# Optimization experiments

Hardware: AMD Instinct MI355X
Metric: run time of the kernel (lower is better)

## Reference

```python
"""One inference step of a 1-layer hybrid decoder: parallel mLSTM + GLA token mixers merged by per-channel sigmoid gates,
inside a macaron pair of half-step SwiGLU FFNs, RMSNorm pre-norm, final RMSNorm.

Inputs:
  x_prompt (BATCH, SEQ, D_MODEL)          new sequences, positions 0..SEQ-1 (zero initial state)
  x_sample (DEC_BATCH, DEC_SEQ, D_MODEL)  new tokens of running sequences at positions PAST_LEN..PAST_LEN+DEC_SEQ-1
  state_conv    (DEPTH, DEC_BATCH, CONV_W-1, M_WIDTH)         last pre-conv mLSTM q/k input rows
  state_mlstm_C (DEPTH, DEC_BATCH, M_HEADS, M_HEAD_DIM, M_HEAD_DIM) stabilised matrix memory (v-dim, k-dim)
  state_mlstm_n (DEPTH, DEC_BATCH, M_HEADS, M_HEAD_DIM)       stabilised normaliser vector
  state_mlstm_m (DEPTH, DEC_BATCH, M_HEADS)                   running-max stabiliser
  state_gla_S   (DEPTH, DEC_BATCH, G_HEADS, G_DK, G_DV)       GLA recurrent state
  followed by the weights (leading DEPTH axis).
Output tuple:
  (y_prompt (BATCH,SEQ,D_MODEL), y_sample (DEC_BATCH,DEC_SEQ,D_MODEL),
   conv_p, C_p, n_p, m_p, S_p   -- prompt final states, same layouts as the state inputs with BATCH in place of DEC_BATCH,
   conv_s, C_s, n_s, m_s, S_s)  -- sample updated states, same layouts as the state inputs.
"""
import jax, jax.numpy as jnp
from jax import lax

D_MODEL = 1024
BATCH = 8
SEQ = 2048
DEPTH = 1
DEC_BATCH = 128
DEC_SEQ = 8

M_HEADS = 4
M_HEAD_DIM = D_MODEL // M_HEADS
M_WIDTH = M_HEADS * M_HEAD_DIM
CONV_W = 4
G_HEADS = 4
G_DK = D_MODEL // (2 * G_HEADS)
G_DV = D_MODEL // G_HEADS
G_KW = G_HEADS * G_DK
G_VW = G_HEADS * G_DV
G_RANK = 16
G_TAU = 16.0
D_FF = 2816
CHUNK = 64
EPS = 1e-6


IN_SPLITS = (M_WIDTH, M_WIDTH, M_WIDTH, 2 * M_HEADS, G_KW, G_KW, G_VW, G_VW, G_RANK, D_MODEL, D_MODEL)
IN_WIDTH = 3 * M_WIDTH + 2 * M_HEADS + 2 * G_KW + 2 * G_VW + G_RANK + 2 * D_MODEL


def _rmsnorm(x, g):
    xf = x.astype(jnp.float32)
    y = xf * lax.rsqrt(jnp.mean(xf * xf, axis=-1, keepdims=True) + EPS)
    return (y * g.astype(jnp.float32)).astype(x.dtype)


def _head_norm(h, g, dtype):
    y = h * lax.rsqrt(jnp.mean(h * h, axis=-1, keepdims=True) + EPS)
    B, H, T, d = h.shape
    y = y.transpose(0, 2, 1, 3).reshape(B, T, H * d)
    return (y * g.astype(jnp.float32)).astype(dtype)


def _swiglu(h, w_up, w_down):
    a, g = jnp.split(h @ w_up, 2, axis=-1)
    return (jax.nn.silu(g) * a) @ w_down


def _causal_conv(u, buf, w, b):
    full = jnp.concatenate([buf.astype(u.dtype), u], axis=1)
    T = u.shape[1]
    y = b
    for j in range(CONV_W):
        y = y + full[:, j:j + T] * w[j]
    return y, full[:, full.shape[1] - (CONV_W - 1):]


def _chunk_len(T):
    return CHUNK if T % CHUNK == 0 else T


def _to_chunks(a, L):
    B, H, T = a.shape[:3]
    a = a.reshape(B, H, T // L, L, *a.shape[3:])
    return jnp.moveaxis(a, 2, 0)


def _mlstm_scan(q, k, v, ig, lf, C0, n0, m0):
    """Exact per-token stabilised mLSTM recurrence in chunkwise-parallel form.
    q,k,v: (B,H,T,d); ig (input-gate pre-act), lf (log forget): (B,H,T);
    C0: (B,H,d,d) [v-dim, k-dim], n0: (B,H,d), m0: (B,H). All float32."""
    B, H, T, d = q.shape
    L = _chunk_len(T)
    xs = tuple(_to_chunks(a, L) for a in (q, k, v, ig, lf))
    causal = jnp.tril(jnp.ones((L, L), dtype=bool))

    def step(carry, inp):
        C, n, m = carry
        qb, kb, vb, ib, fb = inp
        b = jnp.cumsum(fb, axis=-1)
        m_t = b + jnp.maximum(m[..., None], lax.cummax(ib - b, axis=2))
        inter = jnp.exp(b + m[..., None] - m_t)
        logD = b[..., :, None] - b[..., None, :] + ib[..., None, :] - m_t[..., :, None]
        Dm = jnp.exp(jnp.where(causal, logD, -jnp.inf))
        s = jnp.einsum('bhtd,bhsd->bhts', qb, kb) * Dm
        num = inter[..., None] * jnp.einsum('bhtd,bhed->bhte', qb, C) + jnp.einsum('bhts,bhse->bhte', s, vb)
        den = inter * jnp.einsum('bhtd,bhd->bht', qb, n) + jnp.sum(s, axis=-1)
        h = num / jnp.maximum(jnp.abs(den), jnp.exp(-m_t))[..., None]
        m_L = m_t[..., -1]
        w = jnp.exp(b[..., -1:] - b + ib - m_L[..., None])
        decay = jnp.exp(b[..., -1] + m - m_L)
        C_new = decay[..., None, None] * C + jnp.einsum('bhs,bhse,bhsd->bhed', w, vb, kb)
        n_new = decay[..., None] * n + jnp.einsum('bhs,bhsd->bhd', w, kb)
        return (C_new, n_new, m_L), h

    (C, n, m), hc = lax.scan(step, (C0, n0, m0), xs)
    h = jnp.moveaxis(hc, 0, 2).reshape(B, H, T, d)
    return h, C, n, m


def _gla_scan(q, k, v, la, S0):
    """Exact per-token GLA recurrence S_t = diag(a_t) S_{t-1} + k_t^T v_t, o_t = q_t S_t, chunked.
    q,k,la: (B,H,T,dk); v: (B,H,T,dv); S0: (B,H,dk,dv). All float32."""
    B, H, T, _ = q.shape
    dv = v.shape[-1]
    L = _chunk_len(T)
    xs = tuple(_to_chunks(a, L) for a in (q, k, v, la))
    causal = jnp.tril(jnp.ones((L, L), dtype=bool))[:, :, None]

    def step(S, inp):
        qb, kb, vb, ab = inp
        A = jnp.cumsum(ab, axis=2)
        inter = jnp.einsum('bhtd,bhde->bhte', qb * jnp.exp(A), S)
        diff = jnp.where(causal, A[:, :, :, None, :] - A[:, :, None, :, :], -jnp.inf)
        att = jnp.einsum('bhtd,bhtsd,bhsd->bhts', qb, jnp.exp(diff), kb)
        o = inter + jnp.einsum('bhts,bhse->bhte', att, vb)
        A_L = A[:, :, -1]
        S_new = jnp.exp(A_L)[..., None] * S + jnp.einsum('bhsd,bhse->bhde', kb * jnp.exp(A_L[:, :, None] - A), vb)
        return S_new, o

    S, oc = lax.scan(step, S0, xs)
    o = jnp.moveaxis(oc, 0, 2).reshape(B, H, T, dv)
    return o, S


def _mixer(h, conv_buf, C0, n0, m0, S0, W, l):
    B, T, _ = h.shape
    dt = h.dtype
    f32 = jnp.float32
    proj = h @ W['w_in'][l]
    idx, acc = [], 0
    for wdt in IN_SPLITS[:-1]:
        acc += wdt
        idx.append(acc)
    u_m, v_m, o_m, if_m, q_g, k_g, v_g, r_g, a_g, g_a, g_b = jnp.split(proj, idx, axis=-1)

    c, conv_new = _causal_conv(u_m, conv_buf, W['conv_w'][l], W['conv_b'][l])
    ch = jax.nn.silu(c).reshape(B, T, M_HEADS, M_HEAD_DIM)
    q = jnp.einsum('bthd,hde->bhte', ch, W['w_mq'][l]).astype(f32)
    k = (jnp.einsum('bthd,hde->bhte', ch, W['w_mk'][l]) * (M_HEAD_DIM ** -0.5)).astype(f32)
    v = v_m.reshape(B, T, M_HEADS, M_HEAD_DIM).transpose(0, 2, 1, 3).astype(f32)
    gates = (if_m.reshape(B, T, 2, M_HEADS) + W['b_if'][l]).astype(f32)
    ig = gates[:, :, 0].transpose(0, 2, 1)
    lf = jax.nn.log_sigmoid(gates[:, :, 1]).transpose(0, 2, 1)
    hm, C, n, m = _mlstm_scan(q, k, v, ig, lf, C0.astype(f32), n0.astype(f32), m0.astype(f32))
    hm = jax.nn.sigmoid(o_m) * _head_norm(hm, W['g_mhead'][l], dt)

    qg = (q_g.reshape(B, T, G_HEADS, G_DK).transpose(0, 2, 1, 3) * (G_DK ** -0.5)).astype(f32)
    kg = k_g.reshape(B, T, G_HEADS, G_DK).transpose(0, 2, 1, 3).astype(f32)
    vg = v_g.reshape(B, T, G_HEADS, G_DV).transpose(0, 2, 1, 3).astype(f32)
    la = jax.nn.log_sigmoid((a_g @ W['w_a2'][l] + W['b_a'][l]).astype(f32)) / G_TAU
    la = la.reshape(B, T, G_HEADS, G_DK).transpose(0, 2, 1, 3)
    og, S = _gla_scan(qg, kg, vg, la, S0.astype(f32))
    og = jax.nn.silu(r_g) * _head_norm(og, W['g_ghead'][l], dt)

    y = jax.nn.sigmoid(g_a) * (hm @ W['w_pa'][l]) + jax.nn.sigmoid(g_b) * (og @ W['w_pb'][l])
    out = y @ W['w_o'][l]
    return out, conv_new.astype(dt), C.astype(dt), n.astype(dt), m.astype(dt), S.astype(dt)


def _trunk(x, st_conv, st_C, st_n, st_m, st_S, W):
    convs, Cs, ns, ms, Ss = [], [], [], [], []
    for l in range(DEPTH):
        x = x + 0.5 * _swiglu(_rmsnorm(x, W['g_ffn1'][l]), W['w_ffn1_up'][l], W['w_ffn1_down'][l])
        mix, cv, C, n, m, S = _mixer(_rmsnorm(x, W['g_mix'][l]), st_conv[l], st_C[l], st_n[l], st_m[l], st_S[l], W, l)
        x = x + mix
        x = x + 0.5 * _swiglu(_rmsnorm(x, W['g_ffn2'][l]), W['w_ffn2_up'][l], W['w_ffn2_down'][l])
        convs.append(cv); Cs.append(C); ns.append(n); ms.append(m); Ss.append(S)
    y = _rmsnorm(x, W['g_final'])
    return y, jnp.stack(convs), jnp.stack(Cs), jnp.stack(ns), jnp.stack(ms), jnp.stack(Ss)


def setup_inputs(seed: int = 0) -> dict:
    key = jax.random.key(seed)
    ks = iter(jax.random.split(key, 40))
    nrm = lambda shape, s: jax.random.normal(next(ks), shape, jnp.float32) * s
    gain = lambda shape: 1.0 + nrm(shape, 0.05)
    f_bias = jnp.linspace(3.0, 6.0, M_HEADS, dtype=jnp.float32)
    b_if = jnp.stack([nrm((DEPTH, M_HEADS), 0.1), f_bias + nrm((DEPTH, M_HEADS), 0.1)], axis=1)
    return {
        "x_prompt": nrm((BATCH, SEQ, D_MODEL), 1.0),
        "x_sample": nrm((DEC_BATCH, DEC_SEQ, D_MODEL), 1.0),
        "state_conv": nrm((DEPTH, DEC_BATCH, CONV_W - 1, M_WIDTH), 1.0),
        "state_mlstm_C": nrm((DEPTH, DEC_BATCH, M_HEADS, M_HEAD_DIM, M_HEAD_DIM), 0.1),
        "state_mlstm_n": nrm((DEPTH, DEC_BATCH, M_HEADS, M_HEAD_DIM), 0.1),
        "state_mlstm_m": nrm((DEPTH, DEC_BATCH, M_HEADS), 1.0),
        "state_gla_S": nrm((DEPTH, DEC_BATCH, G_HEADS, G_DK, G_DV), 0.1),
        "g_ffn1": gain((DEPTH, D_MODEL)),
        "w_ffn1_up": nrm((DEPTH, D_MODEL, 2 * D_FF), D_MODEL ** -0.5),
        "w_ffn1_down": nrm((DEPTH, D_FF, D_MODEL), D_FF ** -0.5),
        "g_mix": gain((DEPTH, D_MODEL)),
        "w_in": nrm((DEPTH, D_MODEL, IN_WIDTH), D_MODEL ** -0.5),
        "conv_w": nrm((DEPTH, CONV_W, M_WIDTH), CONV_W ** -0.5),
        "conv_b": nrm((DEPTH, M_WIDTH), 0.02),
        "w_mq": nrm((DEPTH, M_HEADS, M_HEAD_DIM, M_HEAD_DIM), M_HEAD_DIM ** -0.5),
        "w_mk": nrm((DEPTH, M_HEADS, M_HEAD_DIM, M_HEAD_DIM), M_HEAD_DIM ** -0.5),
        "b_if": b_if,
        "g_mhead": gain((DEPTH, M_WIDTH)),
        "w_a2": nrm((DEPTH, G_RANK, G_KW), G_RANK ** -0.5),
        "b_a": nrm((DEPTH, G_KW), 0.1),
        "g_ghead": gain((DEPTH, G_VW)),
        "w_pa": nrm((DEPTH, M_WIDTH, D_MODEL), M_WIDTH ** -0.5),
        "w_pb": nrm((DEPTH, G_VW, D_MODEL), G_VW ** -0.5),
        "w_o": nrm((DEPTH, D_MODEL, D_MODEL), D_MODEL ** -0.5),
        "g_ffn2": gain((DEPTH, D_MODEL)),
        "w_ffn2_up": nrm((DEPTH, D_MODEL, 2 * D_FF), D_MODEL ** -0.5),
        "w_ffn2_down": nrm((DEPTH, D_FF, D_MODEL), D_FF ** -0.5),
        "g_final": gain((D_MODEL,)),
    }


def reference(x_prompt, x_sample, state_conv, state_mlstm_C, state_mlstm_n, state_mlstm_m, state_gla_S,
              g_ffn1, w_ffn1_up, w_ffn1_down, g_mix, w_in, conv_w, conv_b, w_mq, w_mk, b_if, g_mhead,
              w_a2, b_a, g_ghead, w_pa, w_pb, w_o, g_ffn2, w_ffn2_up, w_ffn2_down, g_final):
    W = {
        'g_ffn1': g_ffn1, 'w_ffn1_up': w_ffn1_up, 'w_ffn1_down': w_ffn1_down, 'g_mix': g_mix,
        'w_in': w_in, 'conv_w': conv_w, 'conv_b': conv_b, 'w_mq': w_mq, 'w_mk': w_mk, 'b_if': b_if,
        'g_mhead': g_mhead, 'w_a2': w_a2, 'b_a': b_a, 'g_ghead': g_ghead, 'w_pa': w_pa, 'w_pb': w_pb,
        'w_o': w_o, 'g_ffn2': g_ffn2, 'w_ffn2_up': w_ffn2_up, 'w_ffn2_down': w_ffn2_down, 'g_final': g_final,
    }
    B = x_prompt.shape[0]
    dt = x_prompt.dtype
    z_conv = jnp.zeros((DEPTH, B, CONV_W - 1, M_WIDTH), dt)
    z_C = jnp.zeros((DEPTH, B, M_HEADS, M_HEAD_DIM, M_HEAD_DIM), dt)
    z_n = jnp.zeros((DEPTH, B, M_HEADS, M_HEAD_DIM), dt)
    z_m = jnp.zeros((DEPTH, B, M_HEADS), dt)
    z_S = jnp.zeros((DEPTH, B, G_HEADS, G_DK, G_DV), dt)
    y_prompt, conv_p, C_p, n_p, m_p, S_p = _trunk(x_prompt, z_conv, z_C, z_n, z_m, z_S, W)
    y_sample, conv_s, C_s, n_s, m_s, S_s = _trunk(x_sample, state_conv, state_mlstm_C, state_mlstm_n,
                                                  state_mlstm_m, state_gla_S, W)
    return (y_prompt, y_sample, conv_p, C_p, n_p, m_p, S_p, conv_s, C_s, n_s, m_s, S_s)
```

## Files before the change

kernel.hip:

```cpp
#include <hip/hip_runtime.h>
#include <cstdio>
#include <cstdint>
#include <hip/hip_cooperative_groups.h>
namespace cg = cooperative_groups;
namespace mk {
#define LAS __attribute__((address_space(3)))
#define GAS __attribute__((address_space(1)))
typedef unsigned short bf16_t;
typedef short bf16x8 __attribute__((ext_vector_type(8)));
typedef float f32x4 __attribute__((ext_vector_type(4)));
typedef float f32x2 __attribute__((ext_vector_type(2)));
typedef unsigned u32x4 __attribute__((ext_vector_type(4)));
typedef unsigned u32x2 __attribute__((ext_vector_type(2)));

constexpr int D = 1024, FF = 2816, T_P = 16384, T_S = 1024, T = T_P + T_S, SEQ = 2048, NB = 8, DEC_B = 128, DEC_T = 8;
constexpr int NH = 4, HD = 256, GDK = 128, GDV = 256, GKW = 512, INW = 8216;
constexpr int NWAVES = 8, NTHR = 512;
constexpr float EPS = 1e-6f;
constexpr int NCH_P = T_P / 64;
constexpr int NGRP = T / 64;

__device__ __forceinline__ unsigned f2bf(float f) { unsigned u = __builtin_bit_cast(unsigned, f); return (u + 0x7fffu + ((u >> 16) & 1u)) >> 16; }
__device__ __forceinline__ unsigned pk2(float lo, float hi) { return f2bf(lo) | (f2bf(hi) << 16); }
__device__ __forceinline__ float bf2f(unsigned short b) { return __builtin_bit_cast(float, (unsigned)b << 16); }
__device__ __forceinline__ float bflo(unsigned w) { return __builtin_bit_cast(float, w << 16); }
__device__ __forceinline__ float bfhi(unsigned w) { return __builtin_bit_cast(float, w & 0xffff0000u); }
__device__ __forceinline__ float sigmoid_(float x) { return 1.f / (1.f + __expf(-x)); }
__device__ __forceinline__ float silu_(float x) { return x / (1.f + __expf(-x)); }
__device__ __forceinline__ float logsigmoid_(float x) { return fminf(x, 0.f) - log1pf(expf(-fabsf(x))); }
__device__ __forceinline__ float wave_sum(float v) {
#pragma unroll
    for (int o = 1; o < 64; o <<= 1) v += __shfl_xor(v, o);
    return v;
}

#define XB_TMO      128
#define XB_XCNT(j)  (256  + 64 * (j))
#define XB_XSUB(j)  (1280 + 64 * (j))
#define XB_XGEN(j)  (2304 + 64 * (j))
#define XB_TOP      3328
#define XB_TOPGEN   3392
#define XCD_BAR_WORDS 3456
#define XB_SPIN_CAP (1u << 18)
__device__ __forceinline__ unsigned xb_ld(unsigned* p)              { return __hip_atomic_load(p, __ATOMIC_RELAXED, __HIP_MEMORY_SCOPE_AGENT); }
__device__ __forceinline__ unsigned xb_add(unsigned* p, unsigned v) { return __hip_atomic_fetch_add(p, v, __ATOMIC_RELAXED, __HIP_MEMORY_SCOPE_AGENT); }
__device__ __forceinline__ unsigned xb_xcc_id() { return (unsigned)__builtin_amdgcn_s_getreg((3 << 11) | 20) & 0xFu; }
#define XB_SPIN(cond, bar) do { unsigned _sp = 0; while (cond) { __builtin_amdgcn_s_sleep(1); \
    if ((++_sp & 255u) == 0u) { if (xb_ld(&(bar)[XB_TMO])) break; if (_sp > XB_SPIN_CAP) { atomicAdd(&(bar)[XB_TMO], 1u); break; } } } } while (0)
struct XcdBarrier { unsigned* bar; unsigned x; volatile LAS unsigned* st; };
__device__ __forceinline__ XcdBarrier xcd_barrier_post(unsigned* bar, volatile LAS unsigned* st) {
    XcdBarrier b; b.bar = bar; b.x = xb_xcc_id(); b.st = st;
    if (threadIdx.x == 0) (void)xb_add(&bar[XB_XCNT(b.x)], 1u);
    return b;
}
__device__ __forceinline__ void xcd_barrier_complete(unsigned* bar, unsigned x, unsigned& nloc, unsigned& nx) {
    const unsigned G = gridDim.x * gridDim.y * gridDim.z;
    unsigned sum, cnt, mine, sp = 0u;
    for (;;) {
        sum = 0u; cnt = 0u; mine = 0u;
#pragma unroll
        for (unsigned j = 0; j < 16; ++j) { const unsigned c = xb_ld(&bar[XB_XCNT(j)]); sum += c; cnt += (c > 0u) ? 1u : 0u; mine = (j == x) ? c : mine; }
        if (sum == G) break;
        __builtin_amdgcn_s_sleep(1);
        if ((++sp & 255u) == 0u) { if (xb_ld(&bar[XB_TMO])) break; if (sp > XB_SPIN_CAP) { atomicAdd(&bar[XB_TMO], 1u); break; } }
    }
    nloc = mine > 0u ? mine : 1u; nx = cnt > 0u ? cnt : 1u;
}
__device__ __forceinline__ void xcd_barrier(const XcdBarrier& b) {
    asm volatile("s_waitcnt vmcnt(0)" ::: "memory");
    __syncthreads();
    if (threadIdx.x == 0) {
        unsigned* bar = b.bar;
        __builtin_amdgcn_s_waitcnt(0);
        unsigned nloc = b.st[0], nx = b.st[1];
        if (nloc == 0u) { xcd_barrier_complete(bar, b.x, nloc, nx); b.st[0] = nloc; b.st[1] = nx; }
        const unsigned old = xb_add(&bar[XB_XSUB(b.x)], 1u);
        const unsigned gen = old / nloc;
        if (old + 1u == (gen + 1u) * nloc) {
            __builtin_amdgcn_fence(__ATOMIC_RELEASE, "agent");
            asm volatile("s_waitcnt vmcnt(0)" ::: "memory");
            const unsigned og = xb_add(&bar[XB_TOP], 1u);
            const unsigned tg = og / nx;
            if (og + 1u == (tg + 1u) * nx) xb_add(&bar[XB_TOPGEN], 1u);
            else XB_SPIN(xb_ld(&bar[XB_TOPGEN]) == tg, bar);
            __builtin_amdgcn_fence(__ATOMIC_ACQUIRE, "agent");
            xb_add(&bar[XB_XGEN(b.x)], 1u);
            asm volatile("s_waitcnt vmcnt(0)" ::: "memory");
        } else {
            XB_SPIN(xb_ld(&bar[XB_XGEN(b.x)]) == gen, bar);
            __builtin_amdgcn_fence(__ATOMIC_ACQUIRE, "agent");
            asm volatile("s_waitcnt vmcnt(0)" ::: "memory");
        }
    }
    __syncthreads();
}

namespace pg8 {
constexpr int BM = 256, BK = 64, HALF = 128, HTB = HALF * BK * 2, STAGE_BYTES = 8 * HTB, NXCD = 8, WGM = 8;
__host__ __device__ __forceinline__ int lds_byte(int r, int c) { const int st = (r >> 4) * 2 + (c >> 5), rr = r & 15, cc = c & 31, ob = rr * 64 + cc * 2; return st * 1024 + (ob ^ (((ob >> 9) & 1) << 5)); }
__host__ __device__ __forceinline__ void stage_rc(int b, int& R, int& C) { const int st = b / 1024, sb = b % 1024, swz = sb ^ (((sb >> 9) & 1) << 5); R = (st >> 1) * 16 + swz / 64; C = (st & 1) * 32 + (swz % 64) / 2; }
__host__ __device__ __forceinline__ int perm32(int rho) { const int n = rho >> 4, i = rho & 15; return 8 * (i >> 2) + 4 * n + (i & 3); }

struct Unit { int pm, pn, seg, z; };
struct Gemm { const bf16_t* A0; const bf16_t* B0; const bf16_t* A1; const bf16_t* B1; int lda, ldb, K, zA, zB; };
struct Sched {
    int nM0, nN0, nM1, nN1, n0, ntot, G, c;
    __device__ void init(int nM0_, int nN0_, int nz0, int nM1_, int nN1_, int nz1, int G_, int c_) { nM0 = nM0_; nN0 = nN0_; nM1 = nM1_; nN1 = nN1_; n0 = nM0 * nN0 * nz0; ntot = n0 + nM1 * nN1 * nz1; G = G_; c = c_; }
    __device__ bool next(int i, Unit& u) const {
        int L = i * G + c; if (L >= ntot) return false;
        int nM = nM0, nN = nN0; u.seg = 0; if (L >= n0) { L -= n0; nM = nM1; nN = nN1; u.seg = 1; }
        const int nwg = nM * nN; u.z = L / nwg; int wgid = L - u.z * nwg;
        { const int q = nwg / NXCD, r = nwg % NXCD, xcd = wgid % NXCD, off = wgid / NXCD; wgid = (xcd < r ? xcd * (q + 1) : r * (q + 1) + (xcd - r) * q) + off; }
        const int nig = WGM * nN, gid = wgid / nig, fm = gid * WGM, gsz = (nM - fm) < WGM ? (nM - fm) : WGM;
        u.pm = fm + ((wgid % nig) % gsz); u.pn = (wgid % nig) / gsz; return true;
    }
};
template <class Epi>
__device__ __forceinline__ void gemm_phase(LAS unsigned char* lds, const Gemm g, const Sched& S, const Epi& E) {
    int tid_ = threadIdx.x; asm volatile("" : "+v"(tid_));
    const int tid = tid_, wid = __builtin_amdgcn_readfirstlane(tid >> 6), lane = tid & 63, wr = wid >> 2, wc = wid & 3, fr = lane & 15, fq = lane >> 4;
    int K_ = g.K; asm volatile("" : "+s"(K_));
    const int K = K_, nt = K / BK;
    unsigned voffA[2], voffB[2];
#pragma unroll
    for (int i = 0; i < 2; ++i) { int R, C; stage_rc(tid * 16 + i * 8192, R, C); const int Rb = (R & ~31) + perm32(R & 31);
        voffA[i] = (unsigned)(R * g.lda + C) * 2u; voffB[i] = (unsigned)(Rb * g.ldb + C) * 2u; }
    const size_t kstep = (size_t)(BK * 2);
    const size_t hstepA = (size_t)HALF * g.lda * 2, hstepB = (size_t)HALF * g.ldb * 2;
    const unsigned ldsw = (unsigned)wid * 1024u;
    const int aoff = lds_byte(wr * 64 + fr, fq * 8), boff = lds_byte(wc * 32 + fr, fq * 8);
#define PG8_SA(b, h) (((b) * 2 + (h)) * HTB)
#define PG8_SB(b, h) ((4 + (b) * 2 + (h)) * HTB)
#define PG8_STAGE(bufoff, gbase, voff) do { _Pragma("unroll") for (int _i = 0; _i < 2; ++_i) \
        __builtin_amdgcn_global_load_lds((const unsigned*)((const char*)(gbase) + (voff)[_i]), (LAS unsigned*)(lds + (bufoff) + ldsw + _i * 8192), 16, 0, 0); } while (0)
#define PG8_LDA(dst, b, h) do { _Pragma("unroll") for (int m = 0; m < 4; ++m) _Pragma("unroll") for (int k = 0; k < 2; ++k) dst[m][k] = *(const LAS bf16x8*)(lds + PG8_SA(b, h) + aoff + m * 2048 + k * 1024); } while (0)
#define PG8_LDB(dst, b, h) do { _Pragma("unroll") for (int n = 0; n < 2; ++n) _Pragma("unroll") for (int k = 0; k < 2; ++k) dst[n][k] = *(const LAS bf16x8*)(lds + PG8_SB(b, h) + boff + n * 2048 + k * 1024); } while (0)
#define PG8_MMA(ai, bj, At, Bt) do { __builtin_amdgcn_s_setprio(1); _Pragma("unroll") for (int m = 0; m < 4; ++m) _Pragma("unroll") for (int n = 0; n < 2; ++n) _Pragma("unroll") for (int k = 0; k < 2; ++k) \
        acc[ai][bj][m][n] = __builtin_amdgcn_mfma_f32_16x16x32_bf16(Bt[n][k], At[m][k], acc[ai][bj][m][n], 0, 0, 0); __builtin_amdgcn_s_setprio(0); } while (0)
#define PG8_WAIT_V(n) asm volatile("s_waitcnt vmcnt(" #n ")" ::: "memory")
#define PG8_WAIT_L(n) asm volatile("s_waitcnt lgkmcnt(" #n ")" ::: "memory")
#define PG8_BAR __builtin_amdgcn_s_barrier()
#define PG8_SCHED __builtin_amdgcn_sched_barrier(0)
#define PG8_ABASE(u) ((const char*)((u).seg ? g.A1 : g.A0) + ((size_t)(u).z * g.zA) * 2 + (size_t)(u).pm * 2 * hstepA)
#define PG8_BBASE(u) ((const char*)((u).seg ? g.B1 : g.B0) + ((size_t)(u).z * g.zB) * 2 + (size_t)(u).pn * 2 * hstepB)
    Unit cur, nxt; int ui = 0;
    if (!S.next(0, cur)) return;
    f32x4 acc[2][2][4][2];
#pragma unroll
    for (int a = 0; a < 2; ++a)
#pragma unroll
        for (int b = 0; b < 2; ++b)
#pragma unroll
            for (int m = 0; m < 4; ++m)
#pragma unroll
                for (int n = 0; n < 2; ++n) acc[a][b][m][n] = (f32x4){0.f, 0.f, 0.f, 0.f};
    bf16x8 At[4][2], B0[2][2], B1[2][2];
    const char* cA = PG8_ABASE(cur); const char* cB = PG8_BBASE(cur);
    PG8_STAGE(PG8_SB(0, 0), cB, voffB); PG8_STAGE(PG8_SB(0, 1), cB + hstepB, voffB); PG8_STAGE(PG8_SA(0, 0), cA, voffA); PG8_STAGE(PG8_SA(0, 1), cA + hstepA, voffA);
    if (wr == 1) PG8_BAR;
    PG8_WAIT_V(2); PG8_BAR;
    PG8_STAGE(PG8_SB(1, 0), cB + kstep, voffB); PG8_STAGE(PG8_SA(1, 0), cA + kstep, voffA); PG8_STAGE(PG8_SB(1, 1), cB + hstepB + kstep, voffB);
    PG8_WAIT_V(6); PG8_BAR;
    for (;;) {
        const bool has_next = S.next(ui + 1, nxt);
        const char* nA = has_next ? PG8_ABASE(nxt) : cA; const char* nB = has_next ? PG8_BBASE(nxt) : cB;
#ifndef MK_KLOOP_PASSES
#define MK_KLOOP_PASSES 1
#endif
        _Pragma("nounroll") for (int pass_ = 0; pass_ < MK_KLOOP_PASSES; ++pass_) {
        const bool lastpass_ = pass_ == MK_KLOOP_PASSES - 1;
        for (int t = 0; t < nt; t += 2) {
            const bool last = (t == nt - 2);
            const char* a1 = cA + (size_t)(t + 1) * kstep;
            const char* a2 = last ? (lastpass_ ? nA : cA) : cA + (size_t)(t + 2) * kstep; const char* b2 = last ? (lastpass_ ? nB : cB) : cB + (size_t)(t + 2) * kstep;
            const char* a3 = a2 + kstep; const char* b3 = b2 + kstep;
            PG8_LDB(B0, 0, 0); PG8_LDB(B1, 0, 1); PG8_SCHED; PG8_LDA(At, 0, 0); PG8_STAGE(PG8_SA(1, 1), a1 + hstepA, voffA);
            PG8_WAIT_V(8); PG8_WAIT_L(0); PG8_BAR; PG8_MMA(0, 0, At, B0); PG8_MMA(0, 1, At, B1); PG8_BAR; PG8_SCHED;
            PG8_LDA(At, 0, 1); PG8_STAGE(PG8_SB(0, 0), b2, voffB); PG8_STAGE(PG8_SB(0, 1), b2 + hstepB, voffB); PG8_STAGE(PG8_SA(0, 0), a2, voffA);
            PG8_WAIT_V(8); PG8_WAIT_L(0); PG8_BAR; PG8_MMA(1, 0, At, B0); PG8_MMA(1, 1, At, B1); PG8_BAR; PG8_SCHED;
            PG8_LDB(B0, 1, 0); PG8_LDB(B1, 1, 1); PG8_SCHED; PG8_LDA(At, 1, 0); PG8_STAGE(PG8_SA(0, 1), a2 + hstepA, voffA);
            PG8_WAIT_V(8); PG8_WAIT_L(0); PG8_BAR; PG8_MMA(0, 0, At, B0); PG8_MMA(0, 1, At, B1); PG8_BAR; PG8_SCHED;
            PG8_LDA(At, 1, 1); PG8_STAGE(PG8_SB(1, 0), b3, voffB); PG8_STAGE(PG8_SB(1, 1), b3 + hstepB, voffB); PG8_STAGE(PG8_SA(1, 0), a3, voffA);
            PG8_WAIT_V(8); PG8_WAIT_L(0); PG8_BAR; PG8_MMA(1, 0, At, B0); PG8_MMA(1, 1, At, B1); PG8_BAR; PG8_SCHED;
        }
        if (!lastpass_) {
#pragma unroll
            for (int a = 0; a < 2; ++a)
#pragma unroll
                for (int b = 0; b < 2; ++b)
#pragma unroll
                    for (int m = 0; m < 4; ++m)
#pragma unroll
                        for (int n = 0; n < 2; ++n) acc[a][b][m][n] = (f32x4){0.f, 0.f, 0.f, 0.f}; }
        }
        if (wr == 0) PG8_BAR;
        if constexpr (Epi::NEEDS_RS) {
            if (tid < 256) { const float* q_ = E.SSQ + (size_t)((cur.seg ? cur.pn : cur.pm) * 256 + tid) * 16; const f32x4 a_ = *(const f32x4*)q_, b_ = *(const f32x4*)(q_ + 4), c_ = *(const f32x4*)(q_ + 8), d_ = *(const f32x4*)(q_ + 12);
                const float s_ = ((a_.x + a_.y) + (a_.z + a_.w)) + ((b_.x + b_.y) + (b_.z + b_.w)) + ((c_.x + c_.y) + (c_.z + c_.w)) + ((d_.x + d_.y) + (d_.z + d_.w));
                ((LAS float*)(lds + STAGE_BYTES))[tid] = 1.f / sqrtf(s_ * (1.f / 1024.f) + 1e-6f); }
            PG8_WAIT_L(0); PG8_BAR; asm volatile("" ::: "memory");
        }
        E(acc, cur, wr, wc, fr, fq, (const LAS float*)(lds + STAGE_BYTES));
        if (!has_next) break;
#pragma unroll
        for (int a = 0; a < 2; ++a)
#pragma unroll
            for (int b = 0; b < 2; ++b)
#pragma unroll
                for (int m = 0; m < 4; ++m)
#pragma unroll
                    for (int n = 0; n < 2; ++n) acc[a][b][m][n] = (f32x4){0.f, 0.f, 0.f, 0.f};
        cur = nxt; cA = nA; cB = nB; ++ui;
        if (wr == 1) PG8_BAR;
    }
    PG8_WAIT_V(0);
    PG8_BAR;
#undef PG8_SA
#undef PG8_SB
#undef PG8_STAGE
#undef PG8_LDA
#undef PG8_LDB
#undef PG8_MMA
#undef PG8_WAIT_V
#undef PG8_WAIT_L
#undef PG8_BAR
#undef PG8_SCHED
#undef PG8_ABASE
#undef PG8_BBASE
}
}
constexpr size_t MiB = 1u << 20;
constexpr size_t SZ_TD2 = (size_t)T * D * 2;
constexpr size_t WS_CTL = 0;
constexpr size_t WS_W = 1 * MiB;
constexpr size_t W_UP1 = WS_W, W_DN1 = W_UP1 + (size_t)2 * FF * D * 2, W_IN = W_DN1 + (size_t)D * FF * 2;
constexpr int NIN = 8448;
constexpr size_t W_QK = W_IN + (size_t)NIN * D * 2, W_PA = W_QK + (size_t)512 * D * 2, W_PB = W_PA + (size_t)D * D * 2, W_O = W_PB + (size_t)D * D * 2;
constexpr size_t W_UP2 = W_O + (size_t)D * D * 2, W_DN2 = W_UP2 + (size_t)2 * FF * D * 2, W_END = W_DN2 + (size_t)D * FF * 2;
static_assert(W_END <= 61 * MiB, "weights");
constexpr size_t WS_XBF = 61 * MiB;
constexpr size_t WS_MISC = WS_XBF + SZ_TD2;
constexpr size_t M_SSQ = WS_MISC;
constexpr size_t M_GATES = M_SSQ + (size_t)T * 16 * 4;
constexpr size_t M_SC = M_GATES + (size_t)T * 32 * 4;
constexpr size_t M_EAL = M_SC + (size_t)5 * NH * T * 4;
constexpr size_t M_DEN = M_EAL + (size_t)384 * GKW * 4;
constexpr size_t M_END = M_DEN + (size_t)T * 4 * 4;
static_assert(M_END <= WS_MISC + 6 * MiB, "misc");
constexpr size_t WS_ACT = WS_MISC + 6 * MiB;
constexpr size_t A_Q = WS_ACT, A_K = A_Q + SZ_TD2, A_QT = A_K + SZ_TD2;
constexpr size_t WS_SIG = WS_ACT + 94 * MiB;
constexpr size_t S_SIGO = WS_SIG, S_SILUR = S_SIGO + SZ_TD2, S_SIGA = S_SILUR + SZ_TD2, S_SIGB = S_SIGA + SZ_TD2;
constexpr size_t WS_VT = WS_SIG + 4 * SZ_TD2;
constexpr size_t WS_KT = WS_VT + 2 * SZ_TD2;
constexpr size_t WS_G = WS_KT + SZ_TD2;
constexpr size_t G_KT = WS_G, G_KTT = WS_G + SZ_TD2 / 2;
constexpr size_t WS_HN = WS_G + SZ_TD2;
constexpr size_t WS_END = WS_HN + SZ_TD2;
static_assert(A_QT + SZ_TD2 / 2 <= WS_SIG && WS_END <= 502 * MiB, "ws map");
constexpr size_t O_YP = 0, O_YS = 16777216, O_CONVP = 17825792, O_CP = 17850368, O_NP = 19947520, O_MP = 19955712, O_SP = 19955744, O_CONVS = 21004320, O_CS = 21397536, O_NS = 54951968, O_MS = 55083040, O_SS = 55083552, O_END = 71860768;
constexpr size_t DO_OG = 0;
constexpr size_t DO_U = O_CS * 4, DO_QG = DO_U + SZ_TD2, DO_KG = DO_QG + SZ_TD2 / 2, DO_CH = DO_KG + SZ_TD2 / 2;
static_assert(DO_CH + SZ_TD2 <= O_NS * 4, "d_out temporaries");

struct P {
    const float* in[28]; float* out; unsigned char* ws;
};
#define WSP(T_, off) ((T_*)(p.ws + (off)))
#define DOP(T_, off) ((T_*)((unsigned char*)p.out + (off)))

__device__ __forceinline__ int win_src(int n) {
    if (n < 1024) return n;
    if (n < 2048) return 2048 + (n - 1024);
    if (n < 2560) return 3080 + (n - 2048);
    if (n < 3072) return 3592 + (n - 2560);
    if (n < 4096) return 5128 + (n - 3072);
    if (n < 5120) return 6168 + (n - 4096);
    if (n < 6144) return 7192 + (n - 5120);
    if (n < 6400) { const int j = n - 6144; return j < 8 ? 3072 + j : (j < 24 ? 6152 + (j - 8) : -1); }
    if (n < 7424) return 1024 + (n - 6400);
    return 4104 + (n - 7424);
}
__device__ __forceinline__ int up_src(int n) { const int t = n >> 8, r = n & 255; return (r >> 7) * FF + t * 128 + (r & 127); }
template <int MAP>
__device__ __forceinline__ void p0_item(const float* W, int K, int N, const float* gk, float scale, bf16_t* WT, int dst_row0, int ndst, LAS float* scr, int item, int lane) {
    const int nblk = ndst / 32, kb = item / nblk, nb = item % nblk, k0 = 64 * kb, n0 = 32 * nb;
    const int nn = n0 + (lane & 31); const int src = MAP == 0 ? nn : (MAP == 1 ? up_src(nn) : win_src(nn));
    float v[32];
#pragma unroll
    for (int i = 0; i < 32; ++i) { const int kk = 2 * i + (lane >> 5); v[i] = src >= 0 ? W[(size_t)(k0 + kk) * N + src] : 0.f; }
#pragma unroll
    for (int i = 0; i < 32; ++i) scr[(2 * i + (lane >> 5)) * 33 + (lane & 31)] = v[i];
    asm volatile("s_waitcnt lgkmcnt(0)" ::: "memory");
    const int c = lane & 7;
    f32x4 g0 = {scale, scale, scale, scale}, g1 = g0;
    if (gk) { g0 = *(const f32x4*)(gk + k0 + 8 * c) * scale; g1 = *(const f32x4*)(gk + k0 + 8 * c + 4) * scale; }
#pragma unroll
    for (int j = 0; j < 4; ++j) { const int n = (lane >> 3) + 8 * j; const LAS float* s = scr + (8 * c) * 33 + n;
        u32x4 o; o.x = pk2(s[0 * 33] * g0[0], s[1 * 33] * g0[1]); o.y = pk2(s[2 * 33] * g0[2], s[3 * 33] * g0[3]); o.z = pk2(s[4 * 33] * g1[0], s[5 * 33] * g1[1]); o.w = pk2(s[6 * 33] * g1[2], s[7 * 33] * g1[3]);
        *(u32x4*)(WT + (size_t)(dst_row0 + n0 + n) * K + k0 + 8 * c) = o; }
    asm volatile("s_waitcnt lgkmcnt(0)" ::: "memory");
}
__device__ __forceinline__ void p0_prologue(const P& p, LAS unsigned char* lds, int gw, int NGW, int wave, int lane) {
    LAS float* scr = (LAS float*)(lds + wave * 16384);
    constexpr int I_UP = (D / 64) * (2 * FF / 32), I_DN = (FF / 64) * (D / 32), I_IN = (D / 64) * (NIN / 32), I_QK = (D / 64) * (256 / 32), I_SQ = (D / 64) * (D / 32);
    constexpr int NITEMS = 2 * I_UP + 2 * I_DN + I_IN + 2 * I_QK + 3 * I_SQ;
    for (int it = gw; it < NITEMS; it += NGW) {
        int r = it;
        if (r < I_IN) { p0_item<2>(p.in[11], D, INW, p.in[10], 1.f, WSP(bf16_t, W_IN), 0, NIN, scr, r, lane); continue; } r -= I_IN;
        if (r < I_UP) { p0_item<1>(p.in[8], D, 2 * FF, p.in[7], 1.f, WSP(bf16_t, W_UP1), 0, 2 * FF, scr, r, lane); continue; } r -= I_UP;
        if (r < I_UP) { p0_item<1>(p.in[25], D, 2 * FF, p.in[24], 1.f, WSP(bf16_t, W_UP2), 0, 2 * FF, scr, r, lane); continue; } r -= I_UP;
        if (r < I_DN) { p0_item<0>(p.in[9], FF, D, nullptr, 1.f, WSP(bf16_t, W_DN1), 0, D, scr, r, lane); continue; } r -= I_DN;
        if (r < I_DN) { p0_item<0>(p.in[26], FF, D, nullptr, 1.f, WSP(bf16_t, W_DN2), 0, D, scr, r, lane); continue; } r -= I_DN;
        if (r < I_QK) { p0_item<0>(p.in[14], D, 256, nullptr, 1.f, WSP(bf16_t, W_QK), 0, 256, scr, r, lane); continue; } r -= I_QK;
        if (r < I_QK) { p0_item<0>(p.in[15], D, 256, nullptr, 0.0625f, WSP(bf16_t, W_QK), 256, 256, scr, r, lane); continue; } r -= I_QK;
        if (r < I_SQ) { p0_item<0>(p.in[21], D, D, nullptr, 1.f, WSP(bf16_t, W_PA), 0, D, scr, r, lane); continue; } r -= I_SQ;
        if (r < I_SQ) { p0_item<0>(p.in[22], D, D, nullptr, 1.f, WSP(bf16_t, W_PB), 0, D, scr, r, lane); continue; } r -= I_SQ;
        p0_item<0>(p.in[23], D, D, nullptr, 1.f, WSP(bf16_t, W_O), 0, D, scr, r, lane);
    }
    bf16_t* XB = WSP(bf16_t, WS_XBF); float* SSQ = WSP(float, M_SSQ);
    for (int m0 = 2 * gw; m0 < T; m0 += 2 * NGW) {
        f32x4 v[2][4];
#pragma unroll
        for (int r = 0; r < 2; ++r) { const int m = m0 + r; const float* xrow = m < T_P ? p.in[0] + (size_t)m * D : p.in[1] + (size_t)(m - T_P) * D; const f32x4* xr = (const f32x4*)xrow + lane;
#pragma unroll
            for (int j = 0; j < 4; ++j) v[r][j] = xr[64 * j]; }
#pragma unroll
        for (int r = 0; r < 2; ++r) { const int m = m0 + r; float s = 0.f;
#pragma unroll
            for (int j = 0; j < 4; ++j) s += (v[r][j].x * v[r][j].x + v[r][j].y * v[r][j].y) + (v[r][j].z * v[r][j].z + v[r][j].w * v[r][j].w);
            s = wave_sum(s);
            u32x2* o8 = (u32x2*)(XB + (size_t)m * D) + lane;
#pragma unroll
            for (int j = 0; j < 4; ++j) { u32x2 w; w.x = pk2(v[r][j].x, v[r][j].y); w.y = pk2(v[r][j].z, v[r][j].w); o8[64 * j] = w; }
            if (lane < 16) SSQ[(size_t)m * 16 + lane] = lane == 0 ? s : 0.f; }
    }
}
__device__ __forceinline__ float row_rs(const float* SSQ, int row) {
    const f32x4* q = (const f32x4*)(SSQ + (size_t)row * 16); const f32x4 a = q[0], b = q[1], c = q[2], d = q[3];
    const float s = ((a.x + a.y) + (a.z + a.w)) + ((b.x + b.y) + (b.z + b.w)) + ((c.x + c.y) + (c.z + c.w)) + ((d.x + d.y) + (d.z + d.w));
    return 1.f / sqrtf(s * (1.f / D) + EPS);
}

typedef pg8::Unit Unit;
#define EPI_ARGS const f32x4 (&acc)[2][2][4][2], const Unit& u, int wr, int wc, int fr, int fq, const LAS float* rst
struct EpiUp { static constexpr bool NEEDS_RS = true; const float* SSQ; bf16_t* ACT;
    __device__ __forceinline__ void operator()(EPI_ARGS) const {
        const int row0 = u.pm * 256 + wr * 64 + fr, col0 = u.pn * 128 + wc * 32 + 8 * fq;
#pragma unroll
        for (int ai = 0; ai < 2; ++ai)
#pragma unroll
            for (int m = 0; m < 4; ++m) { const int row = row0 + ai * 128 + m * 16; const float rs = rst[wr * 64 + fr + ai * 128 + m * 16]; u32x4 w; unsigned* wp = (unsigned*)&w;
#pragma unroll
                for (int n = 0; n < 2; ++n) { const f32x4 a = acc[ai][0][m][n] * rs, g = acc[ai][1][m][n] * rs;
                    wp[2 * n] = pk2(silu_(g[0]) * a[0], silu_(g[1]) * a[1]); wp[2 * n + 1] = pk2(silu_(g[2]) * a[2], silu_(g[3]) * a[3]); }
                *(u32x4*)(ACT + (size_t)row * FF + col0) = w; }
    }
};
template <int MODE> struct EpiRes { static constexpr bool NEEDS_RS = false; bf16_t* XB; float* XO; float* SSQ; float alpha;
    __device__ __forceinline__ void operator()(EPI_ARGS) const {
        const int row0 = u.pm * 256 + wr * 64 + fr;
#pragma unroll
        for (int ai = 0; ai < 2; ++ai)
#pragma unroll
            for (int m = 0; m < 4; ++m) { const int row = row0 + ai * 128 + m * 16; float ss = 0.f;
#pragma unroll
                for (int bj = 0; bj < 2; ++bj) { const int col = u.pn * 256 + bj * 128 + wc * 32 + 8 * fq; const size_t off = (size_t)row * D + col;
                    const u32x4 xw = *(const u32x4*)(XB + off);
                    const f32x4 x0 = {bflo(xw.x), bfhi(xw.x), bflo(xw.y), bfhi(xw.y)}, x1 = {bflo(xw.z), bfhi(xw.z), bflo(xw.w), bfhi(xw.w)};
                    const f32x4 y0 = x0 + acc[ai][bj][m][0] * alpha, y1 = x1 + acc[ai][bj][m][1] * alpha;
                    if (MODE == 0) { ss += (y0[0] * y0[0] + y0[1] * y0[1]) + (y0[2] * y0[2] + y0[3] * y0[3]) + (y1[0] * y1[0] + y1[1] * y1[1]) + (y1[2] * y1[2] + y1[3] * y1[3]);
                        u32x4 w; w.x = pk2(y0[0], y0[1]); w.y = pk2(y0[2], y0[3]); w.z = pk2(y1[0], y1[1]); w.w = pk2(y1[2], y1[3]); *(u32x4*)(XB + off) = w; }
                    else { *(f32x4*)(XO + off) = y0; *(f32x4*)(XO + off + 4) = y1; } }
                if (MODE == 0) { ss += __shfl_xor(ss, 16); ss += __shfl_xor(ss, 32); if (fq == 0) SSQ[(size_t)row * 16 + u.pn * 4 + wc] = ss; } }
    }
};
struct EpiIn { static constexpr bool NEEDS_RS = true; const float* SSQ; bf16_t *U, *SIGO, *QG, *KG, *SILUR, *SIGA, *SIGB, *VT; float* GATES;
    __device__ __forceinline__ void operator()(EPI_ARGS) const {
        if (u.seg == 0) {
            const int row0 = u.pm * 256 + wr * 64 + fr; const int pn = u.pn;
            bf16_t* dst; int ld, cb, act;
            if (pn < 4) { dst = U; ld = D; cb = pn * 256; act = 0; } else if (pn < 8) { dst = SIGO; ld = D; cb = (pn - 4) * 256; act = 1; }
            else if (pn < 10) { dst = QG; ld = GKW; cb = (pn - 8) * 256; act = 0; } else if (pn < 12) { dst = KG; ld = GKW; cb = (pn - 10) * 256; act = 0; }
            else if (pn < 16) { dst = SILUR; ld = D; cb = (pn - 12) * 256; act = 2; } else if (pn < 20) { dst = SIGA; ld = D; cb = (pn - 16) * 256; act = 1; }
            else { dst = SIGB; ld = D; cb = (pn - 20) * 256; act = 1; }
#pragma unroll
            for (int ai = 0; ai < 2; ++ai)
#pragma unroll
                for (int m = 0; m < 4; ++m) { const int row = row0 + ai * 128 + m * 16; const float rs = rst[wr * 64 + fr + ai * 128 + m * 16];
                    if (pn == 24) { if (wc == 0) { *(f32x4*)(GATES + (size_t)row * 32 + 8 * fq) = acc[ai][0][m][0] * rs; *(f32x4*)(GATES + (size_t)row * 32 + 8 * fq + 4) = acc[ai][0][m][1] * rs; } continue; }
#pragma unroll
                    for (int bj = 0; bj < 2; ++bj) { f32x4 v0 = acc[ai][bj][m][0] * rs, v1 = acc[ai][bj][m][1] * rs;
                        if (act == 1) { for (int i = 0; i < 4; ++i) { v0[i] = sigmoid_(v0[i]); v1[i] = sigmoid_(v1[i]); } }
                        else if (act == 2) { for (int i = 0; i < 4; ++i) { v0[i] = silu_(v0[i]); v1[i] = silu_(v1[i]); } }
                        u32x4 w; w.x = pk2(v0[0], v0[1]); w.y = pk2(v0[2], v0[3]); w.z = pk2(v1[0], v1[1]); w.w = pk2(v1[2], v1[3]);
                        *(u32x4*)(dst + (size_t)row * ld + cb + bj * 128 + wc * 32 + 8 * fq) = w; } }
        } else {
            const int vrow0 = u.pm * 256 + wr * 64 + fr;
            float rs[2][8];
#pragma unroll
            for (int bj = 0; bj < 2; ++bj)
#pragma unroll
                for (int j = 0; j < 8; ++j) rs[bj][j] = rst[bj * 128 + wc * 32 + 8 * fq + j];
#pragma unroll
            for (int ai = 0; ai < 2; ++ai)
#pragma unroll
                for (int m = 0; m < 4; ++m) { const int vr = vrow0 + ai * 128 + m * 16;
#pragma unroll
                    for (int bj = 0; bj < 2; ++bj) { const f32x4 a0 = acc[ai][bj][m][0], a1 = acc[ai][bj][m][1]; u32x4 w;
                        w.x = pk2(a0[0] * rs[bj][0], a0[1] * rs[bj][1]); w.y = pk2(a0[2] * rs[bj][2], a0[3] * rs[bj][3]); w.z = pk2(a1[0] * rs[bj][4], a1[1] * rs[bj][5]); w.w = pk2(a1[2] * rs[bj][6], a1[3] * rs[bj][7]);
                        *(u32x4*)(VT + (size_t)vr * T + u.pn * 256 + bj * 128 + wc * 32 + 8 * fq) = w; } }
        }
    }
};
struct EpiQK { static constexpr bool NEEDS_RS = false; bf16_t *Q, *K, *KT;
    __device__ __forceinline__ void operator()(EPI_ARGS) const {
        const int row0 = u.pm * 256 + wr * 64 + fr;
#pragma unroll
        for (int ai = 0; ai < 2; ++ai)
#pragma unroll
            for (int m = 0; m < 4; ++m) { const int row = row0 + ai * 128 + m * 16;
#pragma unroll
                for (int bj = 0; bj < 2; ++bj) { const f32x4 v0 = acc[ai][bj][m][0], v1 = acc[ai][bj][m][1]; const int cc = bj * 128 + wc * 32 + 8 * fq;
                    u32x4 w; w.x = pk2(v0[0], v0[1]); w.y = pk2(v0[2], v0[3]); w.z = pk2(v1[0], v1[1]); w.w = pk2(v1[2], v1[3]);
                    if (u.seg == 0) *(u32x4*)((u.pn == 0 ? Q : K) + (size_t)row * D + u.z * 256 + cc) = w;
                    else *(u32x4*)(KT + (size_t)(u.z * 256 + row) * T + u.pn * 256 + cc) = w; } }
    }
};
template <int MODE> struct EpiMerge { static constexpr bool NEEDS_RS = false; const bf16_t* G; float* YT; bf16_t* Y;
    __device__ __forceinline__ void operator()(EPI_ARGS) const {
        const int row0 = u.pm * 256 + wr * 64 + fr;
#pragma unroll
        for (int ai = 0; ai < 2; ++ai)
#pragma unroll
            for (int m = 0; m < 4; ++m) { const int row = row0 + ai * 128 + m * 16;
#pragma unroll
                for (int bj = 0; bj < 2; ++bj) { const size_t off = (size_t)row * D + u.pn * 256 + bj * 128 + wc * 32 + 8 * fq;
                    const u32x4 gw = *(const u32x4*)(G + off);
                    f32x4 g0 = {bflo(gw.x), bfhi(gw.x), bflo(gw.y), bfhi(gw.y)}, g1 = {bflo(gw.z), bfhi(gw.z), bflo(gw.w), bfhi(gw.w)};
                    f32x4 y0 = g0 * acc[ai][bj][m][0], y1 = g1 * acc[ai][bj][m][1];
                    if (MODE == 0) { *(f32x4*)(YT + off) = y0; *(f32x4*)(YT + off + 4) = y1; }
                    else { y0 += *(const f32x4*)(YT + off); y1 += *(const f32x4*)(YT + off + 4);
                        u32x4 w; w.x = pk2(y0[0], y0[1]); w.y = pk2(y0[2], y0[3]); w.z = pk2(y1[0], y1[1]); w.w = pk2(y1[2], y1[3]); *(u32x4*)(Y + off) = w; } } }
    }
};
constexpr size_t SC_STRIDE = (size_t)NH * T;
__device__ __forceinline__ void p4_conv(const P& p, size_t gtid, size_t gsz) {
    const bf16_t* U = DOP(const bf16_t, DO_U); bf16_t* CH = DOP(bf16_t, DO_CH);
    const float* cw = p.in[12]; const float* cb = p.in[13]; const float* stc = p.in[2];
    const int c8 = (int)(gtid & 127) * 8; const int rstep = (int)(gsz >> 7);
    float wt[4][8], bs[8];
#pragma unroll
    for (int j = 0; j < 4; ++j) { const f32x4 w0 = *(const f32x4*)(cw + j * D + c8), w1 = *(const f32x4*)(cw + j * D + c8 + 4); wt[j][0] = w0[0]; wt[j][1] = w0[1]; wt[j][2] = w0[2]; wt[j][3] = w0[3]; wt[j][4] = w1[0]; wt[j][5] = w1[1]; wt[j][6] = w1[2]; wt[j][7] = w1[3]; }
    { const f32x4 b0 = *(const f32x4*)(cb + c8), b1 = *(const f32x4*)(cb + c8 + 4); bs[0] = b0[0]; bs[1] = b0[1]; bs[2] = b0[2]; bs[3] = b0[3]; bs[4] = b1[0]; bs[5] = b1[1]; bs[6] = b1[2]; bs[7] = b1[3]; }
#pragma unroll 2
    for (int row = (int)(gtid >> 7); row < T; row += rstep) {
        int t, Tl, seq; if (row < T_P) { t = row & (SEQ - 1); Tl = SEQ; seq = row >> 11; } else { t = (row - T_P) & 7; Tl = DEC_T; seq = (row - T_P) >> 3; }
        float a[8];
#pragma unroll
        for (int i = 0; i < 8; ++i) a[i] = bs[i];
        u32x4 ucur = {0u, 0u, 0u, 0u};
#pragma unroll
        for (int j = 0; j < 4; ++j) { const int tt = t - 3 + j; float uv[8];
            if (tt >= 0) { const u32x4 w = *(const u32x4*)(U + (size_t)(row - 3 + j) * D + c8); if (j == 3) ucur = w;
                uv[0] = bflo(w.x); uv[1] = bfhi(w.x); uv[2] = bflo(w.y); uv[3] = bfhi(w.y); uv[4] = bflo(w.z); uv[5] = bfhi(w.z); uv[6] = bflo(w.w); uv[7] = bfhi(w.w); }
            else if (row >= T_P) { const float* s = stc + ((size_t)seq * 3 + (3 + tt)) * D + c8; const f32x4 s0 = *(const f32x4*)s, s1 = *(const f32x4*)(s + 4);
                uv[0] = s0[0]; uv[1] = s0[1]; uv[2] = s0[2]; uv[3] = s0[3]; uv[4] = s1[0]; uv[5] = s1[1]; uv[6] = s1[2]; uv[7] = s1[3]; }
            else {
#pragma unroll
                for (int i = 0; i < 8; ++i) uv[i] = 0.f; }
#pragma unroll
            for (int i = 0; i < 8; ++i) a[i] += uv[i] * wt[j][i]; }
        u32x4 o; o.x = pk2(silu_(a[0]), silu_(a[1])); o.y = pk2(silu_(a[2]), silu_(a[3])); o.z = pk2(silu_(a[4]), silu_(a[5])); o.w = pk2(silu_(a[6]), silu_(a[7]));
        *(u32x4*)(CH + (size_t)row * D + c8) = o;
        if (t >= Tl - 3) { float* co = (row < T_P ? p.out + O_CONVP : p.out + O_CONVS) + ((size_t)seq * 3 + (t - (Tl - 3))) * D + c8;
            *(f32x4*)co = (f32x4){bflo(ucur.x), bfhi(ucur.x), bflo(ucur.y), bfhi(ucur.y)}; *(f32x4*)(co + 4) = (f32x4){bflo(ucur.z), bfhi(ucur.z), bflo(ucur.w), bfhi(ucur.w)}; }
    }
}
__device__ __forceinline__ void p4_gates(const P& p, LAS unsigned char* lds, int bid, int tid) {
    const float* GATES = WSP(const float, M_GATES); float* SC = WSP(float, M_SC); const float* bif = p.in[16];
    const int lane = tid & 63, w = __builtin_amdgcn_readfirstlane(tid >> 6);
    if (bid < 32) {
        const int b = bid >> 2, h = bid & 3; LAS float* sum = (LAS float*)lds; LAS float* mp = sum + 64;
        const float bi = bif[h], bfg = bif[NH + h]; float a[4], bb[4], cm[4];
#pragma unroll
        for (int j = 0; j < 4; ++j) { const int c = 4 * w + j, row = b * SEQ + c * 64 + lane;
            const float gi = GATES[(size_t)row * 32 + h] + bi, gf = GATES[(size_t)row * 32 + NH + h] + bfg;
            float x = logsigmoid_(gf);
#pragma unroll
            for (int o = 1; o < 64; o <<= 1) { const float y = __shfl_up(x, o, 64); if (lane >= o) x += y; }
            float m = gi - x; a[j] = m;
#pragma unroll
            for (int o = 1; o < 64; o <<= 1) { const float y = __shfl_up(m, o, 64); if (lane >= o) m = fmaxf(m, y); }
            bb[j] = x; cm[j] = m; if (lane == 63) { sum[2 * c] = x; sum[2 * c + 1] = m; } }
        __syncthreads();
        if (tid == 0) { float m = 0.f; for (int c = 0; c < 32; ++c) { mp[c] = m; m = sum[2 * c] + fmaxf(m, sum[2 * c + 1]); } p.out[O_MP + (size_t)b * NH + h] = m; }
        __syncthreads();
#pragma unroll
        for (int j = 0; j < 4; ++j) { const int c = 4 * w + j, row = b * SEQ + c * 64 + lane; const float mprev = mp[c];
            const float Mt = fmaxf(mprev, cm[j]), mt = bb[j] + Mt, ML = __shfl(Mt, 63, 64); const size_t o = (size_t)h * T + row;
            SC[o] = a[j]; SC[SC_STRIDE + o] = Mt; SC[2 * SC_STRIDE + o] = expf(mprev - Mt); SC[3 * SC_STRIDE + o] = expf(a[j] - ML); SC[4 * SC_STRIDE + o] = expf(-mt); }
        __syncthreads();
    } else if (bid < 40) {
        const int job = (bid - 32) * 8 + w, h = job & 3, li = lane & 7, seq = (job >> 2) * 8 + (lane >> 3), row = T_P + seq * 8 + li;
        const float mprev = p.in[5][seq * NH + h];
        const float gi = GATES[(size_t)row * 32 + h] + bif[h], gf = GATES[(size_t)row * 32 + NH + h] + bif[NH + h];
        float b = logsigmoid_(gf);
#pragma unroll
        for (int o = 1; o < 8; o <<= 1) { const float x = __shfl_up(b, o, 8); if (li >= o) b += x; }
        const float a = gi - b; float cm = a;
#pragma unroll
        for (int o = 1; o < 8; o <<= 1) { const float x = __shfl_up(cm, o, 8); if (li >= o) cm = fmaxf(cm, x); }
        const float Mt = fmaxf(mprev, cm), mt = b + Mt, ML = __shfl(Mt, 7, 8), bL = __shfl(b, 7, 8); const size_t o = (size_t)h * T + row;
        SC[o] = a; SC[SC_STRIDE + o] = Mt; SC[2 * SC_STRIDE + o] = expf(mprev - Mt); SC[3 * SC_STRIDE + o] = expf(a - ML); SC[4 * SC_STRIDE + o] = expf(-mt);
        if (li == 7) p.out[O_MS + (size_t)seq * NH + h] = bL + ML;
    }
}
__device__ __forceinline__ void p4_gla(const P& p, int bid, int G, int tid) {
    const float* GATES = WSP(const float, M_GATES); const bf16_t* QG = DOP(const bf16_t, DO_QG); const bf16_t* KG = DOP(const bf16_t, DO_KG);
    bf16_t* QT = WSP(bf16_t, A_QT); bf16_t* KTn = WSP(bf16_t, G_KT); bf16_t* KTT = WSP(bf16_t, G_KTT); float* EAL = WSP(float, M_EAL);
    const int c = tid;
    float w2[16];
#pragma unroll
    for (int r = 0; r < 16; ++r) w2[r] = p.in[18][r * GKW + c];
    const float ba = p.in[19][c];
    for (int g = G - 1 - bid; g < NGRP; g += G) {
        const bool smp = g >= NCH_P; float A = 0.f;
        for (int t8 = 0; t8 < 8; ++t8) {
            unsigned kp[4] = {0u, 0u, 0u, 0u}; float eA = 1.f;
            if (smp) A = 0.f;
#pragma unroll
            for (int j = 0; j < 8; ++j) {
                const int row = g * 64 + t8 * 8 + j;
                const f32x4* ag = (const f32x4*)(GATES + (size_t)row * 32 + 8); float s = ba;
#pragma unroll
                for (int r4 = 0; r4 < 4; ++r4) { const f32x4 a4 = ag[r4]; s += a4[0] * w2[4 * r4] + a4[1] * w2[4 * r4 + 1] + a4[2] * w2[4 * r4 + 2] + a4[3] * w2[4 * r4 + 3]; }
                A += (fminf(s, 0.f) - __logf(1.f + __expf(-fabsf(s)))) * 0.0625f;
                const float q = bf2f(QG[(size_t)row * GKW + c]), k = bf2f(KG[(size_t)row * GKW + c]);
                eA = __expf(A); const float kt = k * __expf(-A);
                QT[(size_t)row * GKW + c] = (bf16_t)f2bf(q * 0.08838834764831845f * eA);
                const unsigned kb = f2bf(kt); KTn[(size_t)row * GKW + c] = (bf16_t)kb;
                if (j & 1) kp[j >> 1] |= kb << 16; else kp[j >> 1] = kb;
            }
            { u32x4 w = {kp[0], kp[1], kp[2], kp[3]}; *(u32x4*)(KTT + (size_t)c * T + g * 64 + t8 * 8) = w; }
            if (smp) EAL[(size_t)(256 + (g - NCH_P) * 8 + t8) * GKW + c] = eA;
            else if (t8 == 7) EAL[(size_t)g * GKW + c] = eA;
        }
    }
}

#define MFMA16(a, b, c) __builtin_amdgcn_mfma_f32_16x16x32_bf16(a, b, c, 0, 0, 0)
#define LBAR() do { asm volatile("s_waitcnt lgkmcnt(0)" ::: "memory"); __builtin_amdgcn_s_barrier(); asm volatile("" ::: "memory"); } while (0)
template <bool ML>
__device__ __forceinline__ void scan_prompt(const P& p, LAS unsigned char* lds, int b, int h, int es) {
    constexpr int DK = ML ? 256 : 128, ES = ML ? 64 : 128, NE = ML ? 80 : 128, NET = NE / 16, NDT = DK / 128  , KS = DK / 32;
    constexpr int QS = DK * 2 + 16, VS = 144;
    constexpr int OFF_Q = 0, OFF_K = OFF_Q + 64 * QS, OFF_V = OFF_K + 64 * QS, OFF_S = OFF_V + NE * VS, OFF_C = OFF_S + 64 * VS, OFF_SC = OFF_C + NE * QS;
    static_assert(OFF_SC + 1280 <= 140 * 1024, "scan LDS");
    constexpr int NT = NET * 4, TPW = (NT + 7) / 8;
    constexpr int QPT = 64 * (DK / 8) / NTHR, VPT = ES * 8 / NTHR;
    int tid_ = threadIdx.x; asm volatile("" : "+v"(tid_));
    const int tid = tid_, w = __builtin_amdgcn_readfirstlane(tid >> 6), lane = tid & 63, fr = lane & 15, fq = lane >> 4;
    const size_t row0 = (size_t)b * SEQ;
    const bf16_t* Qg = ML ? WSP(const bf16_t, A_Q) + row0 * D + h * 256 : WSP(const bf16_t, A_QT) + row0 * GKW + h * 128;
    const bf16_t* Kg = ML ? WSP(const bf16_t, A_K) + row0 * D + h * 256 : WSP(const bf16_t, G_KT) + row0 * GKW + h * 128;
    constexpr int LDQ = ML ? D : GKW;
    const bf16_t* VTg = WSP(const bf16_t, WS_VT) + (size_t)((ML ? 0 : 1024) + h * 256 + es * ES) * T + row0;
    const bf16_t* KTg = (ML ? WSP(const bf16_t, WS_KT) + (size_t)(h * 256) * T : WSP(const bf16_t, G_KTT) + (size_t)(h * 128) * T) + row0;
    const float* SC = WSP(const float, M_SC) + (size_t)h * T + row0;
    const float* EALg = WSP(const float, M_EAL) + (size_t)(b * 32) * GKW + h * 128;
    bf16_t* OUT = ML ? WSP(bf16_t, WS_HN) : DOP(bf16_t, DO_OG);
    LAS float* scal = (LAS float*)(lds + OFF_SC);
    for (int i = tid; i < NE * QS / 4; i += NTHR) ((LAS unsigned*)(lds + OFF_C))[i] = 0u;
    if (ML) for (int i = tid; i < 16 * VS / 4; i += NTHR) ((LAS unsigned*)(lds + OFF_V + ES * VS))[i] = (i < VS / 4) ? 0x3f803f80u : 0u;
    f32x4 accC[NDT][NET];
#pragma unroll
    for (int a = 0; a < NDT; ++a)
#pragma unroll
        for (int e = 0; e < NET; ++e) accC[a][e] = (f32x4){0.f, 0.f, 0.f, 0.f};
    u32x4 sq[QPT], sk[QPT], sv[VPT]; float ssc = 0.f;
#define STAGE_LOAD(c_) do { const size_t r0_ = (size_t)(c_) * 64; \
        _Pragma("unroll") for (int j = 0; j < QPT; ++j) { const int i = tid + NTHR * j, rr = i / (DK / 8), cc = i % (DK / 8); sq[j] = *(const u32x4*)(Qg + (r0_ + rr) * LDQ + cc * 8); sk[j] = *(const u32x4*)(Kg + (r0_ + rr) * LDQ + cc * 8); } \
        _Pragma("unroll") for (int j = 0; j < VPT; ++j) { const int i = tid + NTHR * j, rr = i >> 3, cc = i & 7; sv[j] = *(const u32x4*)(VTg + (size_t)rr * T + r0_ + cc * 8); } \
        if (ML) { if (tid < 320) ssc = SC[(size_t)((tid >> 6) == 3 ? 4 : ((tid >> 6) == 4 ? 3 : (tid >> 6))) * SC_STRIDE + r0_ + (tid & 63)]; } else if (tid < 128) ssc = EALg[(size_t)(c_) * GKW + tid]; } while (0)
#define STAGE_WRITE() do { \
        _Pragma("unroll") for (int j = 0; j < QPT; ++j) { const int i = tid + NTHR * j, rr = i / (DK / 8), cc = i % (DK / 8); *(LAS u32x4*)(lds + OFF_Q + rr * QS + cc * 16) = sq[j]; *(LAS u32x4*)(lds + OFF_K + rr * QS + cc * 16) = sk[j]; } \
        _Pragma("unroll") for (int j = 0; j < VPT; ++j) { const int i = tid + NTHR * j, rr = i >> 3, cc = i & 7; *(LAS u32x4*)(lds + OFF_V + rr * VS + cc * 16) = sv[j]; } \
        if (tid < (ML ? 320 : 128)) scal[tid] = ssc; } while (0)
    STAGE_LOAD(0); STAGE_WRITE(); LBAR();
    for (int c = 0; c < 32; ++c) {
        const size_t r0 = (size_t)c * 64;
        if (c + 1 < 32) STAGE_LOAD(c + 1);
        bf16x8 kt[NDT][2];
#pragma unroll
        for (int a = 0; a < NDT; ++a)
#pragma unroll
            for (int ks = 0; ks < 2; ++ks) kt[a][ks] = *(const bf16x8*)(KTg + (size_t)(16 * (NDT * w + a) + fr) * T + r0 + ks * 32 + 8 * fq);
        const int st = w & 3, tt0 = 2 * (w >> 2);
        f32x4 accS[2] = {(f32x4){0.f, 0.f, 0.f, 0.f}, (f32x4){0.f, 0.f, 0.f, 0.f}};
#pragma unroll
        for (int ks = 0; ks < KS; ++ks) { const bf16x8 af = *(const LAS bf16x8*)(lds + OFF_K + (16 * st + fr) * QS + ks * 64 + fq * 16);
#pragma unroll
            for (int j = 0; j < 2; ++j) { const bf16x8 bfr = *(const LAS bf16x8*)(lds + OFF_Q + (16 * (tt0 + j) + fr) * QS + ks * 64 + fq * 16); accS[j] = MFMA16(af, bfr, accS[j]); } }
#pragma unroll
        for (int j = 0; j < 2; ++j) { const int t = 16 * (tt0 + j) + fr, s0 = 16 * st + 4 * fq; float v[4];
#pragma unroll
            for (int r = 0; r < 4; ++r) { const int s = s0 + r; float x = accS[j][r]; if (ML) x *= __expf(scal[s] - scal[64 + t]); v[r] = (s <= t) ? x : 0.f; }
            u32x2 wv; wv.x = pk2(v[0], v[1]); wv.y = pk2(v[2], v[3]); *(LAS u32x2*)(lds + OFF_S + t * VS + s0 * 2) = wv; }
        f32x4 accO[TPW];
#pragma unroll
        for (int j = 0; j < TPW; ++j) { accO[j] = (f32x4){0.f, 0.f, 0.f, 0.f}; const int id = w + 8 * j;
            if (id < NT) { const int et = id >> 2, tt = id & 3;
#pragma unroll
                for (int ks = 0; ks < KS; ++ks) { const bf16x8 af = *(const LAS bf16x8*)(lds + OFF_C + (16 * et + fr) * QS + ks * 64 + fq * 16), bfr = *(const LAS bf16x8*)(lds + OFF_Q + (16 * tt + fr) * QS + ks * 64 + fq * 16);
                    accO[j] = MFMA16(af, bfr, accO[j]); } } }
        LBAR();
#pragma unroll
        for (int j = 0; j < TPW; ++j) { const int id = w + 8 * j;
            if (id < NT) { const int et = id >> 2, tt = id & 3, t = 16 * tt + fr;
                if (ML) accO[j] = accO[j] * scal[128 + t];
#pragma unroll
                for (int ks = 0; ks < 2; ++ks) { const bf16x8 af = *(const LAS bf16x8*)(lds + OFF_V + (16 * et + fr) * VS + ks * 64 + fq * 16), bfr = *(const LAS bf16x8*)(lds + OFF_S + t * VS + ks * 64 + fq * 16);
                    accO[j] = MFMA16(af, bfr, accO[j]); }
                const size_t grow = row0 + r0 + t;
                if (!ML || et < 4) { u32x2 wv; wv.x = pk2(accO[j][0], accO[j][1]); wv.y = pk2(accO[j][2], accO[j][3]); *(u32x2*)(OUT + grow * D + h * 256 + es * ES + 16 * et + 4 * fq) = wv; }
                else if (es == 0 && fq == 0) WSP(float, M_DEN)[grow * 4 + h] = fmaxf(fabsf(accO[j][0]), scal[192 + t]); } }
        if (ML) { const float dec = scal[128 + 63];
#pragma unroll
            for (int a = 0; a < NDT; ++a)
#pragma unroll
                for (int e = 0; e < NET; ++e) accC[a][e] = accC[a][e] * dec;
#pragma unroll
            for (int ks = 0; ks < 2; ++ks) { const f32x4 w0 = *(const LAS f32x4*)(scal + 256 + ks * 32 + 8 * fq), w1 = *(const LAS f32x4*)(scal + 256 + ks * 32 + 8 * fq + 4);
#pragma unroll
                for (int a = 0; a < NDT; ++a) { const u32x4 kw = __builtin_bit_cast(u32x4, kt[a][ks]); u32x4 o;
                    o.x = pk2(bflo(kw.x) * w0[0], bfhi(kw.x) * w0[1]); o.y = pk2(bflo(kw.y) * w0[2], bfhi(kw.y) * w0[3]); o.z = pk2(bflo(kw.z) * w1[0], bfhi(kw.z) * w1[1]); o.w = pk2(bflo(kw.w) * w1[2], bfhi(kw.w) * w1[3]);
                    kt[a][ks] = __builtin_bit_cast(bf16x8, o); } } }
#pragma unroll
        for (int ks = 0; ks < 2; ++ks)
#pragma unroll
            for (int e = 0; e < NET; ++e) { const bf16x8 bfr = *(const LAS bf16x8*)(lds + OFF_V + (16 * e + fr) * VS + ks * 64 + fq * 16);
#pragma unroll
                for (int a = 0; a < NDT; ++a) accC[a][e] = MFMA16(kt[a][ks], bfr, accC[a][e]); }
        if (!ML) {
#pragma unroll
            for (int a = 0; a < NDT; ++a) { const f32x4 ea = *(const LAS f32x4*)(scal + 16 * (NDT * w + a) + 4 * fq);
#pragma unroll
                for (int e = 0; e < NET; ++e) accC[a][e] = accC[a][e] * ea; } }
        LBAR();
#pragma unroll
        for (int a = 0; a < NDT; ++a)
#pragma unroll
            for (int e = 0; e < NET; ++e) { u32x2 wv; wv.x = pk2(accC[a][e][0], accC[a][e][1]); wv.y = pk2(accC[a][e][2], accC[a][e][3]);
                *(LAS u32x2*)(lds + OFF_C + (16 * e + fr) * QS + (16 * (NDT * w + a) + 4 * fq) * 2) = wv; }
        if (c + 1 < 32) STAGE_WRITE();
        LBAR();
    }
    if (ML) { float* Cp = p.out + O_CP + (size_t)(b * NH + h) * HD * HD; float* np = p.out + O_NP + (size_t)(b * NH + h) * HD;
#pragma unroll
        for (int a = 0; a < NDT; ++a) { const int d = 16 * (NDT * w + a) + 4 * fq;
#pragma unroll
            for (int e = 0; e < 4; ++e) *(f32x4*)(Cp + (size_t)(es * 64 + 16 * e + fr) * HD + d) = accC[a][e];
            if (es == 0 && fr == 0) *(f32x4*)(np + d) = accC[a][NET - 1]; }
    } else { float* Sp = p.out + O_SP + (size_t)(b * NH + h) * GDK * GDV;
#pragma unroll
        for (int a = 0; a < NDT; ++a)
#pragma unroll
            for (int e = 0; e < NET; ++e)
#pragma unroll
                for (int r = 0; r < 4; ++r) Sp[(size_t)(16 * (NDT * w + a) + 4 * fq + r) * GDV + es * 128 + 16 * e + fr] = accC[a][e][r]; }
#undef STAGE_LOAD
#undef STAGE_WRITE
    LBAR();
}
#define SBAR() __syncthreads()
__device__ __forceinline__ void sample_ml(const P& p, LAS unsigned char* lds, int seq, int h) {
    LAS float* qf = (LAS float*)lds; LAS float* kf = qf + 2048; LAS float* vf = kf + 2048; LAS float* n0s = vf + 2048; LAS float* sS = n0s + 256; LAS float* sc = sS + 64; LAS float* qn = sc + 40; LAS float* part = (LAS float*)(lds + 32768);
    int tid_ = threadIdx.x; asm volatile("" : "+v"(tid_));
    const int tid = tid_, w = __builtin_amdgcn_readfirstlane(tid >> 6), lane = tid & 63, fr = lane & 15, fq = lane >> 4;
    const size_t R0 = (size_t)T_P + (size_t)seq * 8, sh = (size_t)seq * NH + h;
    { const int t = tid >> 6, d4 = (tid & 63) * 4;
      const u32x2 qw = *(const u32x2*)(WSP(const bf16_t, A_Q) + (R0 + t) * D + h * 256 + d4), kw = *(const u32x2*)(WSP(const bf16_t, A_K) + (R0 + t) * D + h * 256 + d4);
      *(LAS f32x4*)(qf + t * 256 + d4) = (f32x4){bflo(qw.x), bfhi(qw.x), bflo(qw.y), bfhi(qw.y)}; *(LAS f32x4*)(kf + t * 256 + d4) = (f32x4){bflo(kw.x), bfhi(kw.x), bflo(kw.y), bfhi(kw.y)}; }
    if (tid < 256) { const u32x4 vw = *(const u32x4*)(WSP(const bf16_t, WS_VT) + (size_t)(h * 256 + tid) * T + R0);
        vf[0 * 256 + tid] = bflo(vw.x); vf[1 * 256 + tid] = bfhi(vw.x); vf[2 * 256 + tid] = bflo(vw.y); vf[3 * 256 + tid] = bfhi(vw.y); vf[4 * 256 + tid] = bflo(vw.z); vf[5 * 256 + tid] = bfhi(vw.z); vf[6 * 256 + tid] = bflo(vw.w); vf[7 * 256 + tid] = bfhi(vw.w);
        n0s[tid] = p.in[4][sh * HD + tid]; }
    if (tid < 40) sc[tid] = WSP(const float, M_SC)[(size_t)(tid >> 3) * SC_STRIDE + (size_t)h * T + R0 + (tid & 7)];
    SBAR();
    if (tid < 64) { const int t = tid >> 3, s = tid & 7; float dot = 0.f;
        for (int d = 0; d < 256; ++d) dot += qf[t * 256 + d] * kf[s * 256 + d];
        sS[tid] = (s <= t) ? dot * expf(sc[s] - sc[8 + t]) : 0.f; }
    else if (tid < 72) { const int t = tid - 64; float dot = 0.f; for (int d = 0; d < 256; ++d) dot += qf[t * 256 + d] * n0s[d]; qn[t] = dot; }
    SBAR();
    if (tid < 8) { float den = sc[16 + tid] * qn[tid]; for (int s = 0; s < 8; ++s) den += sS[tid * 8 + s]; WSP(float, M_DEN)[(R0 + tid) * 4 + h] = fmaxf(fabsf(den), sc[32 + tid]); }
    const int d0 = 32 * w + 8 * fq; const float dec = sc[16 + 7];
    float kr[8][8];
#pragma unroll
    for (int s = 0; s < 8; ++s) { const f32x4 k0 = *(const LAS f32x4*)(kf + s * 256 + d0), k1 = *(const LAS f32x4*)(kf + s * 256 + d0 + 4); const float ws_ = sc[24 + s];
        kr[s][0] = k0[0] * ws_; kr[s][1] = k0[1] * ws_; kr[s][2] = k0[2] * ws_; kr[s][3] = k0[3] * ws_; kr[s][4] = k1[0] * ws_; kr[s][5] = k1[1] * ws_; kr[s][6] = k1[2] * ws_; kr[s][7] = k1[3] * ws_; }
    bf16x8 qfrag; { u32x4 o = {0u, 0u, 0u, 0u}; if (fr < 8) { const f32x4 q0 = *(const LAS f32x4*)(qf + fr * 256 + d0), q1 = *(const LAS f32x4*)(qf + fr * 256 + d0 + 4);
        o.x = pk2(q0[0], q0[1]); o.y = pk2(q0[2], q0[3]); o.z = pk2(q1[0], q1[1]); o.w = pk2(q1[2], q1[3]); } qfrag = __builtin_bit_cast(bf16x8, o); }
    if (fr == 0) { float nn[8];
#pragma unroll
        for (int j = 0; j < 8; ++j) { float a = dec * n0s[d0 + j];
#pragma unroll
            for (int s = 0; s < 8; ++s) a += kr[s][j]; nn[j] = a; }
        float* no = p.out + O_NS + sh * HD + d0; *(f32x4*)no = (f32x4){nn[0], nn[1], nn[2], nn[3]}; *(f32x4*)(no + 4) = (f32x4){nn[4], nn[5], nn[6], nn[7]}; }
    const float* C0 = p.in[3] + sh * HD * HD; float* Cn = p.out + O_CS + sh * HD * HD;
#pragma unroll 4
    for (int strip = 0; strip < 16; ++strip) { const int e = 16 * strip + fr;
        const f32x4 c0 = *(const f32x4*)(C0 + (size_t)e * HD + d0), c1 = *(const f32x4*)(C0 + (size_t)e * HD + d0 + 4);
        float cn[8] = {c0[0] * dec, c0[1] * dec, c0[2] * dec, c0[3] * dec, c1[0] * dec, c1[1] * dec, c1[2] * dec, c1[3] * dec};
#pragma unroll
        for (int s = 0; s < 8; ++s) { const float vv = vf[s * 256 + e];
#pragma unroll
            for (int j = 0; j < 8; ++j) cn[j] += vv * kr[s][j]; }
        *(f32x4*)(Cn + (size_t)e * HD + d0) = (f32x4){cn[0], cn[1], cn[2], cn[3]}; *(f32x4*)(Cn + (size_t)e * HD + d0 + 4) = (f32x4){cn[4], cn[5], cn[6], cn[7]};
        u32x4 o; o.x = pk2(c0[0], c0[1]); o.y = pk2(c0[2], c0[3]); o.z = pk2(c1[0], c1[1]); o.w = pk2(c1[2], c1[3]);
        const f32x4 acc = MFMA16(__builtin_bit_cast(bf16x8, o), qfrag, ((f32x4){0.f, 0.f, 0.f, 0.f}));
        if (fr < 8) {
#pragma unroll
            for (int r = 0; r < 4; ++r) part[(size_t)(w * 256 + 16 * strip + 4 * fq + r) * 8 + fr] = acc[r]; } }
    SBAR();
    { const int t = tid >> 6, e4 = (tid & 63) * 4; float o4[4];
#pragma unroll
      for (int i = 0; i < 4; ++i) { float qc = 0.f;
#pragma unroll
          for (int ww = 0; ww < 8; ++ww) qc += part[(size_t)(ww * 256 + e4 + i) * 8 + t];
          float a = sc[16 + t] * qc;
#pragma unroll
          for (int s = 0; s < 8; ++s) a += sS[t * 8 + s] * vf[s * 256 + e4 + i];
          o4[i] = a; }
      u32x2 wv; wv.x = pk2(o4[0], o4[1]); wv.y = pk2(o4[2], o4[3]); *(u32x2*)(WSP(bf16_t, WS_HN) + (R0 + t) * D + h * 256 + e4) = wv; }
    SBAR();
}
__device__ __forceinline__ void sample_gla(const P& p, LAS unsigned char* lds, int seq, int h) {
    LAS float* qf = (LAS float*)lds; LAS float* kf = qf + 1024; LAS float* vf = kf + 1024; LAS float* eal = vf + 2048; LAS float* att = eal + 128; LAS float* part = (LAS float*)(lds + 32768);
    int tid_ = threadIdx.x; asm volatile("" : "+v"(tid_));
    const int tid = tid_, w = __builtin_amdgcn_readfirstlane(tid >> 6), lane = tid & 63;
    const size_t R0 = (size_t)T_P + (size_t)seq * 8, sh = (size_t)seq * NH + h;
    { const int t = tid >> 6, d2 = (tid & 63) * 2;
      const unsigned qw = *(const unsigned*)(WSP(const bf16_t, A_QT) + (R0 + t) * GKW + h * 128 + d2), kw = *(const unsigned*)(WSP(const bf16_t, G_KT) + (R0 + t) * GKW + h * 128 + d2);
      qf[t * 128 + d2] = bflo(qw); qf[t * 128 + d2 + 1] = bfhi(qw); kf[t * 128 + d2] = bflo(kw); kf[t * 128 + d2 + 1] = bfhi(kw); }
    if (tid < 256) { const u32x4 vw = *(const u32x4*)(WSP(const bf16_t, WS_VT) + (size_t)(1024 + h * 256 + tid) * T + R0);
        vf[0 * 256 + tid] = bflo(vw.x); vf[1 * 256 + tid] = bfhi(vw.x); vf[2 * 256 + tid] = bflo(vw.y); vf[3 * 256 + tid] = bfhi(vw.y); vf[4 * 256 + tid] = bflo(vw.z); vf[5 * 256 + tid] = bfhi(vw.z); vf[6 * 256 + tid] = bflo(vw.w); vf[7 * 256 + tid] = bfhi(vw.w); }
    else if (tid < 384) eal[tid - 256] = WSP(const float, M_EAL)[(size_t)(256 + seq) * GKW + h * 128 + (tid - 256)];
    SBAR();
    if (tid < 64) { const int t = tid >> 3, s = tid & 7; float dot = 0.f; for (int d = 0; d < 128; ++d) dot += qf[t * 128 + d] * kf[s * 128 + d]; att[tid] = (s <= t) ? dot : 0.f; }
    const int e4 = 4 * lane;
    f32x4 vr[8], ai[8];
#pragma unroll
    for (int s = 0; s < 8; ++s) { vr[s] = *(const LAS f32x4*)(vf + s * 256 + e4); ai[s] = (f32x4){0.f, 0.f, 0.f, 0.f}; }
    const float* S0 = p.in[6] + sh * GDK * GDV; float* Sn = p.out + O_SS + sh * GDK * GDV;
#pragma unroll 4
    for (int dd = 0; dd < 16; ++dd) { const int d = 16 * w + dd;
        const f32x4 s0 = *(const f32x4*)(S0 + (size_t)d * GDV + e4); f32x4 up = s0;
#pragma unroll
        for (int s = 0; s < 8; ++s) { up += vr[s] * kf[s * 128 + d]; ai[s] += s0 * qf[s * 128 + d]; }
        *(f32x4*)(Sn + (size_t)d * GDV + e4) = up * eal[d]; }
#pragma unroll
    for (int t = 0; t < 8; ++t) *(LAS f32x4*)(part + (size_t)(w * 8 + t) * 256 + e4) = ai[t];
    SBAR();
    { const int t = tid >> 6; f32x4 o = {0.f, 0.f, 0.f, 0.f};
#pragma unroll
      for (int ww = 0; ww < 8; ++ww) o += *(const LAS f32x4*)(part + (size_t)(ww * 8 + t) * 256 + e4);
#pragma unroll
      for (int s = 0; s < 8; ++s) o += *(const LAS f32x4*)(vf + s * 256 + e4) * att[t * 8 + s];
      u32x2 wv; wv.x = pk2(o[0], o[1]); wv.y = pk2(o[2], o[3]); *(u32x2*)(DOP(bf16_t, DO_OG) + (R0 + t) * D + h * 256 + e4) = wv; }
    SBAR();
}
#ifndef MK_SCAN_PARTS
#define MK_SCAN_PARTS 3
#endif
__device__ __forceinline__ void p5_scan(const P& p, LAS unsigned char* lds, int bid, int G, unsigned* counter, int parts) {
    if (parts & 1) for (int it = bid; it < 192; it += G) {
        if (it < 128) scan_prompt<true>(p, lds, it >> 4, (it >> 2) & 3, it & 3);
        else { const int i = it - 128; scan_prompt<false>(p, lds, i >> 3, (i >> 1) & 3, i & 1); }
    }
    LAS int* slot = (LAS int*)(lds + 140 * 1024);
    if (parts & 2) for (;;) {
        if (threadIdx.x == 0) *slot = (int)atomicAdd(counter, 1u);
        SBAR();
        const int it = *slot;
        SBAR();
        if (it >= 1024) break;
        if (it < 512) sample_ml(p, lds, it >> 2, it & 3); else sample_gla(p, lds, (it - 512) >> 2, it & 3);
    }
}
__device__ __forceinline__ void p5b_norm(const P& p, int gw, int NGW, int lane) {
    const bf16_t* HN = WSP(const bf16_t, WS_HN); const bf16_t* OG = DOP(const bf16_t, DO_OG); const bf16_t* SIGO = WSP(const bf16_t, S_SIGO); const bf16_t* SILUR = WSP(const bf16_t, S_SILUR);
    bf16_t* HM = WSP(bf16_t, A_Q); bf16_t* OGN = WSP(bf16_t, A_K); const float* DEN = WSP(const float, M_DEN);
    const int h = lane >> 4, c0 = h * 256 + (lane & 15) * 16;
    float gm[16], gg[16];
#pragma unroll
    for (int i = 0; i < 16; ++i) { gm[i] = p.in[17][c0 + i]; gg[i] = p.in[20][c0 + i]; }
#pragma unroll 2
    for (int row = gw; row < T; row += NGW) {
#pragma unroll
        for (int br = 0; br < 2; ++br) {
            const bf16_t* src = (br == 0 ? HN : OG) + (size_t)row * D + c0; const bf16_t* gsrc = (br == 0 ? SIGO : SILUR) + (size_t)row * D + c0;
            const u32x4 a = *(const u32x4*)src, b = *(const u32x4*)(src + 8), ga = *(const u32x4*)gsrc, gb = *(const u32x4*)(gsrc + 8);
            float v[16] = {bflo(a.x), bfhi(a.x), bflo(a.y), bfhi(a.y), bflo(a.z), bfhi(a.z), bflo(a.w), bfhi(a.w), bflo(b.x), bfhi(b.x), bflo(b.y), bfhi(b.y), bflo(b.z), bfhi(b.z), bflo(b.w), bfhi(b.w)};
            float gt[16] = {bflo(ga.x), bfhi(ga.x), bflo(ga.y), bfhi(ga.y), bflo(ga.z), bfhi(ga.z), bflo(ga.w), bfhi(ga.w), bflo(gb.x), bfhi(gb.x), bflo(gb.y), bfhi(gb.y), bflo(gb.z), bfhi(gb.z), bflo(gb.w), bfhi(gb.w)};
            float ss = 0.f;
#pragma unroll
            for (int i = 0; i < 16; ++i) ss += v[i] * v[i];
            ss += __shfl_xor(ss, 1); ss += __shfl_xor(ss, 2); ss += __shfl_xor(ss, 4); ss += __shfl_xor(ss, 8);
            float extra = EPS; if (br == 0) { const float dn = DEN[(size_t)row * 4 + h]; extra = EPS * dn * dn; }
            const float sc = 1.f / sqrtf(ss * (1.f / 256.f) + extra);
            unsigned o[8];
#pragma unroll
            for (int i = 0; i < 8; ++i) { const float g0 = br == 0 ? gm[2 * i] : gg[2 * i], g1 = br == 0 ? gm[2 * i + 1] : gg[2 * i + 1]; o[i] = pk2(gt[2 * i] * g0 * v[2 * i] * sc, gt[2 * i + 1] * g1 * v[2 * i + 1] * sc); }
            bf16_t* dst = (br == 0 ? HM : OGN) + (size_t)row * D + c0;
            *(u32x4*)dst = (u32x4){o[0], o[1], o[2], o[3]}; *(u32x4*)(dst + 8) = (u32x4){o[4], o[5], o[6], o[7]};
        }
    }
}
__device__ __forceinline__ void p10_final(const P& p, int gw, int NGW, int lane) {
    const f32x4* g4 = (const f32x4*)p.in[27] + lane; f32x4 g[4];
#pragma unroll
    for (int j = 0; j < 4; ++j) g[j] = g4[64 * j];
#pragma unroll 2
    for (int row = gw; row < T; row += NGW) {
        f32x4* xr = (f32x4*)(p.out + (size_t)row * D) + lane; f32x4 v[4]; float s = 0.f;
#pragma unroll
        for (int j = 0; j < 4; ++j) { v[j] = xr[64 * j]; s += (v[j].x * v[j].x + v[j].y * v[j].y) + (v[j].z * v[j].z + v[j].w * v[j].w); }
        const float rs = 1.f / sqrtf(wave_sum(s) * (1.f / D) + EPS);
#pragma unroll
        for (int j = 0; j < 4; ++j) xr[64 * j] = v[j] * rs * g[j];
    }
}
constexpr int LDS_BYTES = 147456;
constexpr int CW_CNT = 64;
constexpr int CW_BAR = 1024;
constexpr int CTL_ZERO_BYTES = 32768;
#ifndef MK_PH_LO
#define MK_PH_LO 0
#endif
#ifndef MK_PH_HI
#define MK_PH_HI 99
#endif
#ifndef MK_REP
#define MK_REP 0
#endif
__global__ void __launch_bounds__(NTHR, 2) mk_fwd(P p) {
    cg::grid_group grid = cg::this_grid();
    extern __shared__ __attribute__((aligned(16))) unsigned char lds_raw[];
    LAS unsigned char* lds = (LAS unsigned char*)lds_raw;
    const int bid = blockIdx.x, G = gridDim.x, NGW = G * NWAVES; const size_t gsz = (size_t)G * NTHR;
    if (threadIdx.x < 4) ((LAS unsigned*)(lds + 140 * 1024 + 16))[threadIdx.x] = 0u;
    __syncthreads();
    const XcdBarrier xbar = xcd_barrier_post((unsigned*)(p.ws + WS_CTL) + CW_BAR, (volatile LAS unsigned*)(lds + 140 * 1024 + 16));
#define GRID_BAR() xcd_barrier(xbar)
#define TIDX() int tid = threadIdx.x; asm volatile("" : "+v"(tid)); const int lane = tid & 63, wave = __builtin_amdgcn_readfirstlane(tid >> 6), gw = bid * NWAVES + wave; const size_t gtid = (size_t)bid * NTHR + tid; (void)lane; (void)gw; (void)gtid
    float* SSQ = WSP(float, M_SSQ); float* XRES = p.out;
    bf16_t* XBF = WSP(bf16_t, WS_XBF); bf16_t* ACT = WSP(bf16_t, WS_ACT);
    constexpr int NM = T / 256;
#define PH(k) (MK_PH_LO <= (k) && (k) <= MK_PH_HI)
#define PHASE_BEGIN(k) _Pragma("nounroll") for (int rep_ = 0; rep_ <= ((MK_REP >> (k)) & 1); ++rep_) { if (rep_) GRID_BAR(); if (PH(k)) {
#define PHASE_END } }
    PHASE_BEGIN(0) TIDX(); p0_prologue(p, lds, gw, NGW, wave, lane); PHASE_END
    grid.sync();
    PHASE_BEGIN(1) pg8::Gemm g{XBF, WSP(bf16_t, W_UP1), nullptr, nullptr, D, D, D, 0, 0}; pg8::Sched S; S.init(NM, 2 * FF / 256, 1, 0, 0, 0, G, bid);
        EpiUp E{SSQ, ACT}; pg8::gemm_phase(lds, g, S, E); PHASE_END
    GRID_BAR();
    PHASE_BEGIN(2) pg8::Gemm g{ACT, WSP(bf16_t, W_DN1), nullptr, nullptr, FF, FF, FF, 0, 0}; pg8::Sched S; S.init(NM, D / 256, 1, 0, 0, 0, G, bid);
        EpiRes<0> E{XBF, XRES, SSQ, 0.5f}; pg8::gemm_phase(lds, g, S, E); PHASE_END
    GRID_BAR();
    PHASE_BEGIN(3) const bf16_t* Wi = WSP(bf16_t, W_IN); pg8::Gemm g{XBF, Wi, Wi + (size_t)6400 * D, XBF, D, D, D, 0, 0}; pg8::Sched S; S.init(NM, 25, 1, 8, NM, 1, G, bid);
        EpiIn E{SSQ, DOP(bf16_t, DO_U), WSP(bf16_t, S_SIGO), DOP(bf16_t, DO_QG), DOP(bf16_t, DO_KG), WSP(bf16_t, S_SILUR), WSP(bf16_t, S_SIGA), WSP(bf16_t, S_SIGB), WSP(bf16_t, WS_VT), WSP(float, M_GATES)};
        pg8::gemm_phase(lds, g, S, E); PHASE_END
    GRID_BAR();
    PHASE_BEGIN(4) TIDX(); p4_gates(p, lds, bid, tid); p4_gla(p, bid, G, tid); { const int ncb = G > 32 ? G - 16 : G; if (bid < ncb) p4_conv(p, gtid, (size_t)ncb * NTHR); } PHASE_END
    GRID_BAR();
    PHASE_BEGIN(5) const bf16_t* Wqk = WSP(bf16_t, W_QK); const bf16_t* CH = DOP(bf16_t, DO_CH); pg8::Gemm g{CH, Wqk, Wqk + (size_t)256 * D, CH, D, D, 256, 256, 256}; pg8::Sched S; S.init(NM, 2, 4, 1, NM, 4, G, bid);
        EpiQK E{WSP(bf16_t, A_Q), WSP(bf16_t, A_K), WSP(bf16_t, WS_KT)}; pg8::gemm_phase(lds, g, S, E); PHASE_END
    GRID_BAR();
    PHASE_BEGIN(6) p5_scan(p, lds, bid, G, (unsigned*)(p.ws + WS_CTL) + CW_CNT + rep_, rep_ ? MK_SCAN_PARTS : 3); PHASE_END
    GRID_BAR();
    PHASE_BEGIN(7) TIDX(); p5b_norm(p, gw, NGW, lane); PHASE_END
    GRID_BAR();
    PHASE_BEGIN(8) pg8::Sched S; S.init(NM, D / 256, 1, 0, 0, 0, G, bid); float* YT = WSP(float, WS_VT); bf16_t* Y = WSP(bf16_t, WS_KT);
        { pg8::Gemm g{WSP(bf16_t, A_Q), WSP(bf16_t, W_PA), nullptr, nullptr, D, D, D, 0, 0}; EpiMerge<0> E{WSP(bf16_t, S_SIGA), YT, Y}; pg8::gemm_phase(lds, g, S, E); }
        { pg8::Gemm g{WSP(bf16_t, A_K), WSP(bf16_t, W_PB), nullptr, nullptr, D, D, D, 0, 0}; EpiMerge<1> E{WSP(bf16_t, S_SIGB), YT, Y}; pg8::gemm_phase(lds, g, S, E); } PHASE_END
    GRID_BAR();
    PHASE_BEGIN(9) pg8::Gemm g{WSP(bf16_t, WS_KT), WSP(bf16_t, W_O), nullptr, nullptr, D, D, D, 0, 0}; pg8::Sched S; S.init(NM, D / 256, 1, 0, 0, 0, G, bid);
        EpiRes<0> E{XBF, XRES, SSQ, 1.0f}; pg8::gemm_phase(lds, g, S, E); PHASE_END
    GRID_BAR();
    PHASE_BEGIN(10) pg8::Gemm g{XBF, WSP(bf16_t, W_UP2), nullptr, nullptr, D, D, D, 0, 0}; pg8::Sched S; S.init(NM, 2 * FF / 256, 1, 0, 0, 0, G, bid);
        EpiUp E{SSQ, ACT}; pg8::gemm_phase(lds, g, S, E); PHASE_END
    GRID_BAR();
    PHASE_BEGIN(11) pg8::Gemm g{ACT, WSP(bf16_t, W_DN2), nullptr, nullptr, FF, FF, FF, 0, 0}; pg8::Sched S; S.init(NM, D / 256, 1, 0, 0, 0, G, bid);
        EpiRes<1> E{XBF, XRES, SSQ, 0.5f}; pg8::gemm_phase(lds, g, S, E); PHASE_END
    GRID_BAR();
#ifdef MK_EXTRA_SYNCS
    for (int i_ = 0; i_ < MK_EXTRA_SYNCS; ++i_) GRID_BAR();
#endif
    PHASE_BEGIN(12) TIDX(); p10_final(p, gw, NGW, lane); PHASE_END
#undef PH
#undef TIDX
#undef PHASE_BEGIN
#undef PHASE_END
#undef GRID_BAR
}
}

static int mk_launch(void* const* d_in, const int* in_sizes, int n_in, void* d_out, int out_size, void* d_ws, size_t ws_size, hipStream_t stream) {
    static int grid = 0;
    if (grid == 0) {
        if (n_in != 28 || (size_t)out_size != mk::O_END || ws_size < mk::WS_END) { fprintf(stderr, "kernel_launch: built for 28 inputs, %zu outputs, >= %zu bytes of workspace; got n_in %d, out %d, ws %zu; nothing launched\n", (size_t)mk::O_END, (size_t)mk::WS_END, n_in, out_size, ws_size); grid = -1; return -1; }
        int dev = 0, cus = 0, per_cu = 0;
        if (hipGetDevice(&dev) != hipSuccess || hipDeviceGetAttribute(&cus, hipDeviceAttributeMultiprocessorCount, dev) != hipSuccess) { grid = -1; return -1; }
        if (hipFuncSetAttribute((const void*)mk::mk_fwd, hipFuncAttributeMaxDynamicSharedMemorySize, mk::LDS_BYTES) != hipSuccess) { fprintf(stderr, "kernel_launch: hipFuncSetAttribute failed\n"); grid = -1; return -1; }
        if (hipOccupancyMaxActiveBlocksPerMultiprocessor(&per_cu, (const void*)mk::mk_fwd, mk::NTHR, mk::LDS_BYTES) != hipSuccess || per_cu < 1) { fprintf(stderr, "kernel_launch: occupancy query reports %d blocks per CU\n", per_cu); grid = -1; (void)hipGetLastError(); return -1; }
        grid = cus;
    }
    if (grid < 0) return -1;
    if (hipMemsetAsync((char*)d_ws + mk::WS_CTL, 0, mk::CTL_ZERO_BYTES, stream) != hipSuccess) return -1;
    mk::P prm{}; for (int i = 0; i < 28; ++i) prm.in[i] = (const float*)d_in[i]; prm.out = (float*)d_out; prm.ws = (unsigned char*)d_ws;
    void* args[] = {&prm};
    const hipError_t e = hipLaunchCooperativeKernel((const void*)mk::mk_fwd, dim3(grid), dim3(mk::NTHR), args, mk::LDS_BYTES, stream);
    if (e != hipSuccess) { fprintf(stderr, "cooperative launch failed: %s (grid %d)\n", hipGetErrorString(e), grid); return -1; }
    return 0;
}
extern "C" void kernel_launch(void* const* d_in, const int* in_sizes, int n_in, void* d_out, int out_size, void* d_ws, size_t ws_size, hipStream_t stream) {
    (void)mk_launch(d_in, in_sizes, n_in, d_out, out_size, d_ws, ws_size, stream);
}
```

Baseline: 1.787 ms.

## Fuse gated merge GEMMs into one K-concatenated GEMM, rebalance scan tiles

The two merge projections (mLSTM and GLA branches, each gated by a per-channel sigmoid) become one GEMM over a 2*D-wide K dimension. Weights and activations are interleaved, and a mid-K hook rescales the partial accumulator by the gate ratio GA/GB, so the final epilogue only multiplies by GB. This drops the fp32 intermediate YT round trip and one GEMM pass. The change also switches pk2 to a native bf16 vector convert, re-tiles the intra-chunk scan to skip fully masked causal tiles with different LDS padding, and zero-fills the S buffer. The ratio trick can be numerically fragile when a gate is tiny, although it is clamped at 1e-30.

```diff
diff --git a/kernel.hip b/kernel.hip
--- a/kernel.hip
+++ b/kernel.hip
@@ -21,7 +21,8 @@
 constexpr int NGRP = T / 64;
 
 __device__ __forceinline__ unsigned f2bf(float f) { unsigned u = __builtin_bit_cast(unsigned, f); return (u + 0x7fffu + ((u >> 16) & 1u)) >> 16; }
-__device__ __forceinline__ unsigned pk2(float lo, float hi) { return f2bf(lo) | (f2bf(hi) << 16); }
+typedef __bf16 bf16x2n __attribute__((ext_vector_type(2)));
+__device__ __forceinline__ unsigned pk2(float lo, float hi) { const f32x2 v = {lo, hi}; return __builtin_bit_cast(unsigned, __builtin_convertvector(v, bf16x2n)); }
 __device__ __forceinline__ float bf2f(unsigned short b) { return __builtin_bit_cast(float, (unsigned)b << 16); }
 __device__ __forceinline__ float bflo(unsigned w) { return __builtin_bit_cast(float, w << 16); }
 __device__ __forceinline__ float bfhi(unsigned w) { return __builtin_bit_cast(float, w & 0xffff0000u); }
@@ -170,6 +171,7 @@
         _Pragma("nounroll") for (int pass_ = 0; pass_ < MK_KLOOP_PASSES; ++pass_) {
         const bool lastpass_ = pass_ == MK_KLOOP_PASSES - 1;
         for (int t = 0; t < nt; t += 2) {
+            if constexpr (Epi::MID_HOOK) { if (t == (nt >> 1)) E.mid(acc, cur, wr, wc, fr, fq); }
             const bool last = (t == nt - 2);
             const char* a1 = cA + (size_t)(t + 1) * kstep;
             const char* a2 = last ? (lastpass_ ? nA : cA) : cA + (size_t)(t + 2) * kstep; const char* b2 = last ? (lastpass_ ? nB : cB) : cB + (size_t)(t + 2) * kstep;
@@ -283,7 +285,8 @@
 }
 __device__ __forceinline__ int up_src(int n) { const int t = n >> 8, r = n & 255; return (r >> 7) * FF + t * 128 + (r & 127); }
 template <int MAP>
-__device__ __forceinline__ void p0_item(const float* W, int K, int N, const float* gk, float scale, bf16_t* WT, int dst_row0, int ndst, LAS float* scr, int item, int lane) {
+__device__ __forceinline__ void p0_item(const float* W, int K, int N, const float* gk, float scale, bf16_t* WT, int dst_row0, int ndst, LAS float* scr, int item, int lane, int ldw = 0, int kd0 = 0) {
+    if (ldw == 0) ldw = K;
     const int nblk = ndst / 32, kb = item / nblk, nb = item % nblk, k0 = 64 * kb, n0 = 32 * nb;
     const int nn = n0 + (lane & 31); const int src = MAP == 0 ? nn : (MAP == 1 ? up_src(nn) : win_src(nn));
     float v[32];
@@ -298,7 +301,7 @@
 #pragma unroll
     for (int j = 0; j < 4; ++j) { const int n = (lane >> 3) + 8 * j; const LAS float* s = scr + (8 * c) * 33 + n;
         u32x4 o; o.x = pk2(s[0 * 33] * g0[0], s[1 * 33] * g0[1]); o.y = pk2(s[2 * 33] * g0[2], s[3 * 33] * g0[3]); o.z = pk2(s[4 * 33] * g1[0], s[5 * 33] * g1[1]); o.w = pk2(s[6 * 33] * g1[2], s[7 * 33] * g1[3]);
-        *(u32x4*)(WT + (size_t)(dst_row0 + n0 + n) * K + k0 + 8 * c) = o; }
+        *(u32x4*)(WT + (size_t)(dst_row0 + n0 + n) * ldw + kd0 + k0 + 8 * c) = o; }
     asm volatile("s_waitcnt lgkmcnt(0)" ::: "memory");
 }
 __device__ __forceinline__ void p0_prologue(const P& p, LAS unsigned char* lds, int gw, int NGW, int wave, int lane) {
@@ -314,8 +317,8 @@
         if (r < I_DN) { p0_item<0>(p.in[26], FF, D, nullptr, 1.f, WSP(bf16_t, W_DN2), 0, D, scr, r, lane); continue; } r -= I_DN;
         if (r < I_QK) { p0_item<0>(p.in[14], D, 256, nullptr, 1.f, WSP(bf16_t, W_QK), 0, 256, scr, r, lane); continue; } r -= I_QK;
         if (r < I_QK) { p0_item<0>(p.in[15], D, 256, nullptr, 0.0625f, WSP(bf16_t, W_QK), 256, 256, scr, r, lane); continue; } r -= I_QK;
-        if (r < I_SQ) { p0_item<0>(p.in[21], D, D, nullptr, 1.f, WSP(bf16_t, W_PA), 0, D, scr, r, lane); continue; } r -= I_SQ;
-        if (r < I_SQ) { p0_item<0>(p.in[22], D, D, nullptr, 1.f, WSP(bf16_t, W_PB), 0, D, scr, r, lane); continue; } r -= I_SQ;
+        if (r < I_SQ) { p0_item<0>(p.in[21], D, D, nullptr, 1.f, WSP(bf16_t, W_PA), 0, D, scr, r, lane, 2 * D, 0); continue; } r -= I_SQ;
+        if (r < I_SQ) { p0_item<0>(p.in[22], D, D, nullptr, 1.f, WSP(bf16_t, W_PA), 0, D, scr, r, lane, 2 * D, D); continue; } r -= I_SQ;
         p0_item<0>(p.in[23], D, D, nullptr, 1.f, WSP(bf16_t, W_O), 0, D, scr, r, lane);
     }
     bf16_t* XB = WSP(bf16_t, WS_XBF); float* SSQ = WSP(float, M_SSQ);
@@ -344,7 +347,7 @@
 
 typedef pg8::Unit Unit;
 #define EPI_ARGS const f32x4 (&acc)[2][2][4][2], const Unit& u, int wr, int wc, int fr, int fq, const LAS float* rst
-struct EpiUp { static constexpr bool NEEDS_RS = true; const float* SSQ; bf16_t* ACT;
+struct EpiUp { static constexpr bool NEEDS_RS = true; static constexpr bool MID_HOOK = false; const float* SSQ; bf16_t* ACT;
     __device__ __forceinline__ void operator()(EPI_ARGS) const {
         const int row0 = u.pm * 256 + wr * 64 + fr, col0 = u.pn * 128 + wc * 32 + 8 * fq;
 #pragma unroll
@@ -357,7 +360,7 @@
                 *(u32x4*)(ACT + (size_t)row * FF + col0) = w; }
     }
 };
-template <int MODE> struct EpiRes { static constexpr bool NEEDS_RS = false; bf16_t* XB; float* XO; float* SSQ; float alpha;
+template <int MODE> struct EpiRes { static constexpr bool NEEDS_RS = false; static constexpr bool MID_HOOK = false; bf16_t* XB; float* XO; float* SSQ; float alpha;
     __device__ __forceinline__ void operator()(EPI_ARGS) const {
         const int row0 = u.pm * 256 + wr * 64 + fr;
 #pragma unroll
@@ -375,7 +378,7 @@
                 if (MODE == 0) { ss += __shfl_xor(ss, 16); ss += __shfl_xor(ss, 32); if (fq == 0) SSQ[(size_t)row * 16 + u.pn * 4 + wc] = ss; } }
     }
 };
-struct EpiIn { static constexpr bool NEEDS_RS = true; const float* SSQ; bf16_t *U, *SIGO, *QG, *KG, *SILUR, *SIGA, *SIGB, *VT; float* GATES;
+struct EpiIn { static constexpr bool NEEDS_RS = true; static constexpr bool MID_HOOK = false; const float* SSQ; bf16_t *U, *SIGO, *QG, *KG, *SILUR, *SIGA, *SIGB, *VT; float* GATES;
     __device__ __forceinline__ void operator()(EPI_ARGS) const {
         if (u.seg == 0) {
             const int row0 = u.pm * 256 + wr * 64 + fr; const int pn = u.pn;
@@ -413,7 +416,7 @@
         }
     }
 };
-struct EpiQK { static constexpr bool NEEDS_RS = false; bf16_t *Q, *K, *KT;
+struct EpiQK { static constexpr bool NEEDS_RS = false; static constexpr bool MID_HOOK = false; bf16_t *Q, *K, *KT;
     __device__ __forceinline__ void operator()(EPI_ARGS) const {
         const int row0 = u.pm * 256 + wr * 64 + fr;
 #pragma unroll
@@ -427,7 +430,23 @@
                     else *(u32x4*)(KT + (size_t)(u.z * 256 + row) * T + u.pn * 256 + cc) = w; } }
     }
 };
-template <int MODE> struct EpiMerge { static constexpr bool NEEDS_RS = false; const bf16_t* G; float* YT; bf16_t* Y;
+struct EpiMerge { static constexpr bool NEEDS_RS = false; static constexpr bool MID_HOOK = true; const bf16_t* GA; const bf16_t* GB; bf16_t* Y;
+    __device__ __forceinline__ void mid(f32x4 (&acc)[2][2][4][2], const Unit& u, int wr, int wc, int fr, int fq) const {
+        int row0 = u.pm * 256 + wr * 64 + fr; asm volatile("" : "+v"(row0));
+#pragma unroll
+        for (int ai = 0; ai < 2; ++ai)
+#pragma unroll
+            for (int m = 0; m < 4; ++m) { const int row = row0 + ai * 128 + m * 16;
+#pragma unroll
+                for (int bj = 0; bj < 2; ++bj) { const size_t off = (size_t)row * D + u.pn * 256 + bj * 128 + wc * 32 + 8 * fq;
+                    const u32x4 a = *(const u32x4*)(GA + off), b = *(const u32x4*)(GB + off);
+#define RAT(x, y) ((x) * __builtin_amdgcn_rcpf(fmaxf((y), 1e-30f)))
+                    const f32x4 r0 = {RAT(bflo(a.x), bflo(b.x)), RAT(bfhi(a.x), bfhi(b.x)), RAT(bflo(a.y), bflo(b.y)), RAT(bfhi(a.y), bfhi(b.y))};
+                    const f32x4 r1 = {RAT(bflo(a.z), bflo(b.z)), RAT(bfhi(a.z), bfhi(b.z)), RAT(bflo(a.w), bflo(b.w)), RAT(bfhi(a.w), bfhi(b.w))};
+#undef RAT
+                    acc[ai][bj][m][0] = acc[ai][bj][m][0] * r0; acc[ai][bj][m][1] = acc[ai][bj][m][1] * r1; }
+                asm volatile("" ::: "memory"); }
+    }
     __device__ __forceinline__ void operator()(EPI_ARGS) const {
         const int row0 = u.pm * 256 + wr * 64 + fr;
 #pragma unroll
@@ -436,12 +455,10 @@
             for (int m = 0; m < 4; ++m) { const int row = row0 + ai * 128 + m * 16;
 #pragma unroll
                 for (int bj = 0; bj < 2; ++bj) { const size_t off = (size_t)row * D + u.pn * 256 + bj * 128 + wc * 32 + 8 * fq;
-                    const u32x4 gw = *(const u32x4*)(G + off);
-                    f32x4 g0 = {bflo(gw.x), bfhi(gw.x), bflo(gw.y), bfhi(gw.y)}, g1 = {bflo(gw.z), bfhi(gw.z), bflo(gw.w), bfhi(gw.w)};
-                    f32x4 y0 = g0 * acc[ai][bj][m][0], y1 = g1 * acc[ai][bj][m][1];
-                    if (MODE == 0) { *(f32x4*)(YT + off) = y0; *(f32x4*)(YT + off + 4) = y1; }
-                    else { y0 += *(const f32x4*)(YT + off); y1 += *(const f32x4*)(YT + off + 4);
-                        u32x4 w; w.x = pk2(y0[0], y0[1]); w.y = pk2(y0[2], y0[3]); w.z = pk2(y1[0], y1[1]); w.w = pk2(y1[2], y1[3]); *(u32x4*)(Y + off) = w; } } }
+                    const u32x4 b = *(const u32x4*)(GB + off);
+                    const f32x4 y0 = acc[ai][bj][m][0] * (f32x4){fmaxf(bflo(b.x), 1e-30f), fmaxf(bfhi(b.x), 1e-30f), fmaxf(bflo(b.y), 1e-30f), fmaxf(bfhi(b.y), 1e-30f)};
+                    const f32x4 y1 = acc[ai][bj][m][1] * (f32x4){fmaxf(bflo(b.z), 1e-30f), fmaxf(bfhi(b.z), 1e-30f), fmaxf(bflo(b.w), 1e-30f), fmaxf(bfhi(b.w), 1e-30f)};
+                    u32x4 w; w.x = pk2(y0[0], y0[1]); w.y = pk2(y0[2], y0[3]); w.z = pk2(y1[0], y1[1]); w.w = pk2(y1[2], y1[3]); *(u32x4*)(Y + off) = w; } }
     }
 };
 constexpr size_t SC_STRIDE = (size_t)NH * T;
@@ -554,10 +571,10 @@
 template <bool ML>
 __device__ __forceinline__ void scan_prompt(const P& p, LAS unsigned char* lds, int b, int h, int es) {
     constexpr int DK = ML ? 256 : 128, ES = ML ? 64 : 128, NE = ML ? 80 : 128, NET = NE / 16, NDT = DK / 128  , KS = DK / 32;
-    constexpr int QS = DK * 2 + 16, VS = 144;
+    constexpr int QS = DK * 2 + 32, VS = 160;
     constexpr int OFF_Q = 0, OFF_K = OFF_Q + 64 * QS, OFF_V = OFF_K + 64 * QS, OFF_S = OFF_V + NE * VS, OFF_C = OFF_S + 64 * VS, OFF_SC = OFF_C + NE * QS;
     static_assert(OFF_SC + 1280 <= 140 * 1024, "scan LDS");
-    constexpr int NT = NET * 4, TPW = (NT + 7) / 8;
+    constexpr int TPW = ML ? 3 : 4;
     constexpr int QPT = 64 * (DK / 8) / NTHR, VPT = ES * 8 / NTHR;
     int tid_ = threadIdx.x; asm volatile("" : "+v"(tid_));
     const int tid = tid_, w = __builtin_amdgcn_readfirstlane(tid >> 6), lane = tid & 63, fr = lane & 15, fq = lane >> 4;
@@ -572,6 +589,7 @@
     bf16_t* OUT = ML ? WSP(bf16_t, WS_HN) : DOP(bf16_t, DO_OG);
     LAS float* scal = (LAS float*)(lds + OFF_SC);
     for (int i = tid; i < NE * QS / 4; i += NTHR) ((LAS unsigned*)(lds + OFF_C))[i] = 0u;
+    for (int i = tid; i < 64 * VS / 4; i += NTHR) ((LAS unsigned*)(lds + OFF_S))[i] = 0u;
     if (ML) for (int i = tid; i < 16 * VS / 4; i += NTHR) ((LAS unsigned*)(lds + OFF_V + ES * VS))[i] = (i < VS / 4) ? 0x3f803f80u : 0u;
     f32x4 accC[NDT][NET];
 #pragma unroll
@@ -596,33 +614,35 @@
         for (int a = 0; a < NDT; ++a)
 #pragma unroll
             for (int ks = 0; ks < 2; ++ks) kt[a][ks] = *(const bf16x8*)(KTg + (size_t)(16 * (NDT * w + a) + fr) * T + r0 + ks * 32 + 8 * fq);
-        const int st = w & 3, tt0 = 2 * (w >> 2);
-        f32x4 accS[2] = {(f32x4){0.f, 0.f, 0.f, 0.f}, (f32x4){0.f, 0.f, 0.f, 0.f}};
-#pragma unroll
-        for (int ks = 0; ks < KS; ++ks) { const bf16x8 af = *(const LAS bf16x8*)(lds + OFF_K + (16 * st + fr) * QS + ks * 64 + fq * 16);
-#pragma unroll
-            for (int j = 0; j < 2; ++j) { const bf16x8 bfr = *(const LAS bf16x8*)(lds + OFF_Q + (16 * (tt0 + j) + fr) * QS + ks * 64 + fq * 16); accS[j] = MFMA16(af, bfr, accS[j]); } }
-#pragma unroll
-        for (int j = 0; j < 2; ++j) { const int t = 16 * (tt0 + j) + fr, s0 = 16 * st + 4 * fq; float v[4];
-#pragma unroll
-            for (int r = 0; r < 4; ++r) { const int s = s0 + r; float x = accS[j][r]; if (ML) x *= __expf(scal[s] - scal[64 + t]); v[r] = (s <= t) ? x : 0.f; }
-            u32x2 wv; wv.x = pk2(v[0], v[1]); wv.y = pk2(v[2], v[3]); *(LAS u32x2*)(lds + OFF_S + t * VS + s0 * 2) = wv; }
+        if (w < 6) {
+            const int st = w < 2 ? 0 : (w == 2 ? 1 : (w == 3 ? 2 : (w == 4 ? 1 : 3))), tt0 = w == 0 ? 0 : (w == 2 ? 1 : (w >= 4 ? 3 : 2)); const int ntl = w < 4 ? 2 : 1;
+            f32x4 accS[2] = {(f32x4){0.f, 0.f, 0.f, 0.f}, (f32x4){0.f, 0.f, 0.f, 0.f}};
+#pragma unroll
+            for (int ks = 0; ks < KS; ++ks) { const bf16x8 af = *(const LAS bf16x8*)(lds + OFF_K + (16 * st + fr) * QS + ks * 64 + fq * 16);
+                { const bf16x8 bfr = *(const LAS bf16x8*)(lds + OFF_Q + (16 * tt0 + fr) * QS + ks * 64 + fq * 16); accS[0] = MFMA16(af, bfr, accS[0]); }
+                if (ntl == 2) { const bf16x8 bfr = *(const LAS bf16x8*)(lds + OFF_Q + (16 * (tt0 + 1) + fr) * QS + ks * 64 + fq * 16); accS[1] = MFMA16(af, bfr, accS[1]); } }
+#pragma unroll
+            for (int j = 0; j < 2; ++j) if (j < ntl) { const int t = 16 * (tt0 + j) + fr, s0 = 16 * st + 4 * fq; float v[4];
+#pragma unroll
+                for (int r = 0; r < 4; ++r) { const int s = s0 + r; float x = accS[j][r]; if (ML) x *= __expf(scal[s] - scal[64 + t]); v[r] = (s <= t) ? x : 0.f; }
+                u32x2 wv; wv.x = pk2(v[0], v[1]); wv.y = pk2(v[2], v[3]); *(LAS u32x2*)(lds + OFF_S + t * VS + s0 * 2) = wv; }
+        }
+        const int ttq = ML ? (w & 3) : (w & 3), et0 = ML ? (w < 4 ? 3 : 0) : 4 * (w >> 2), ntq = ML ? (w < 4 ? 2 : 3) : 4;
         f32x4 accO[TPW];
 #pragma unroll
-        for (int j = 0; j < TPW; ++j) { accO[j] = (f32x4){0.f, 0.f, 0.f, 0.f}; const int id = w + 8 * j;
-            if (id < NT) { const int et = id >> 2, tt = id & 3;
-#pragma unroll
-                for (int ks = 0; ks < KS; ++ks) { const bf16x8 af = *(const LAS bf16x8*)(lds + OFF_C + (16 * et + fr) * QS + ks * 64 + fq * 16), bfr = *(const LAS bf16x8*)(lds + OFF_Q + (16 * tt + fr) * QS + ks * 64 + fq * 16);
-                    accO[j] = MFMA16(af, bfr, accO[j]); } } }
+        for (int j = 0; j < TPW; ++j) accO[j] = (f32x4){0.f, 0.f, 0.f, 0.f};
+#pragma unroll
+        for (int ks = 0; ks < KS; ++ks) { const bf16x8 bfr = *(const LAS bf16x8*)(lds + OFF_Q + (16 * ttq + fr) * QS + ks * 64 + fq * 16);
+#pragma unroll
+            for (int j = 0; j < TPW; ++j) if (j < ntq) { const bf16x8 af = *(const LAS bf16x8*)(lds + OFF_C + (16 * (et0 + j) + fr) * QS + ks * 64 + fq * 16); accO[j] = MFMA16(af, bfr, accO[j]); } }
         LBAR();
-#pragma unroll
-        for (int j = 0; j < TPW; ++j) { const int id = w + 8 * j;
-            if (id < NT) { const int et = id >> 2, tt = id & 3, t = 16 * tt + fr;
+        { const int t = 16 * ttq + fr; const size_t grow = row0 + r0 + t; const int nks = ttq < 2 ? 1 : 2;
+#pragma unroll
+          for (int j = 0; j < TPW; ++j) if (j < ntq) { const int et = et0 + j;
                 if (ML) accO[j] = accO[j] * scal[128 + t];
 #pragma unroll
-                for (int ks = 0; ks < 2; ++ks) { const bf16x8 af = *(const LAS bf16x8*)(lds + OFF_V + (16 * et + fr) * VS + ks * 64 + fq * 16), bfr = *(const LAS bf16x8*)(lds + OFF_S + t * VS + ks * 64 + fq * 16);
+                for (int ks = 0; ks < 2; ++ks) if (ks < nks) { const bf16x8 af = *(const LAS bf16x8*)(lds + OFF_V + (16 * et + fr) * VS + ks * 64 + fq * 16), bfr = *(const LAS bf16x8*)(lds + OFF_S + t * VS + ks * 64 + fq * 16);
                     accO[j] = MFMA16(af, bfr, accO[j]); }
-                const size_t grow = row0 + r0 + t;
                 if (!ML || et < 4) { u32x2 wv; wv.x = pk2(accO[j][0], accO[j][1]); wv.y = pk2(accO[j][2], accO[j][3]); *(u32x2*)(OUT + grow * D + h * 256 + es * ES + 16 * et + 4 * fq) = wv; }
                 else if (es == 0 && fq == 0) WSP(float, M_DEN)[grow * 4 + h] = fmaxf(fabsf(accO[j][0]), scal[192 + t]); } }
         if (ML) { const float dec = scal[128 + 63];
@@ -789,7 +809,7 @@
 }
 __device__ __forceinline__ void p5b_norm(const P& p, int gw, int NGW, int lane) {
     const bf16_t* HN = WSP(const bf16_t, WS_HN); const bf16_t* OG = DOP(const bf16_t, DO_OG); const bf16_t* SIGO = WSP(const bf16_t, S_SIGO); const bf16_t* SILUR = WSP(const bf16_t, S_SILUR);
-    bf16_t* HM = WSP(bf16_t, A_Q); bf16_t* OGN = WSP(bf16_t, A_K); const float* DEN = WSP(const float, M_DEN);
+    bf16_t* HMO = WSP(bf16_t, A_Q); const float* DEN = WSP(const float, M_DEN);
     const int h = lane >> 4, c0 = h * 256 + (lane & 15) * 16;
     float gm[16], gg[16];
 #pragma unroll
@@ -811,7 +831,7 @@
             unsigned o[8];
 #pragma unroll
             for (int i = 0; i < 8; ++i) { const float g0 = br == 0 ? gm[2 * i] : gg[2 * i], g1 = br == 0 ? gm[2 * i + 1] : gg[2 * i + 1]; o[i] = pk2(gt[2 * i] * g0 * v[2 * i] * sc, gt[2 * i + 1] * g1 * v[2 * i + 1] * sc); }
-            bf16_t* dst = (br == 0 ? HM : OGN) + (size_t)row * D + c0;
+            bf16_t* dst = HMO + (size_t)row * (2 * D) + br * D + c0;
             *(u32x4*)dst = (u32x4){o[0], o[1], o[2], o[3]}; *(u32x4*)(dst + 8) = (u32x4){o[4], o[5], o[6], o[7]};
         }
     }
@@ -880,9 +900,8 @@
     GRID_BAR();
     PHASE_BEGIN(7) TIDX(); p5b_norm(p, gw, NGW, lane); PHASE_END
     GRID_BAR();
-    PHASE_BEGIN(8) pg8::Sched S; S.init(NM, D / 256, 1, 0, 0, 0, G, bid); float* YT = WSP(float, WS_VT); bf16_t* Y = WSP(bf16_t, WS_KT);
-        { pg8::Gemm g{WSP(bf16_t, A_Q), WSP(bf16_t, W_PA), nullptr, nullptr, D, D, D, 0, 0}; EpiMerge<0> E{WSP(bf16_t, S_SIGA), YT, Y}; pg8::gemm_phase(lds, g, S, E); }
-        { pg8::Gemm g{WSP(bf16_t, A_K), WSP(bf16_t, W_PB), nullptr, nullptr, D, D, D, 0, 0}; EpiMerge<1> E{WSP(bf16_t, S_SIGB), YT, Y}; pg8::gemm_phase(lds, g, S, E); } PHASE_END
+    PHASE_BEGIN(8) pg8::Gemm g{WSP(bf16_t, A_Q), WSP(bf16_t, W_PA), nullptr, nullptr, 2 * D, 2 * D, 2 * D, 0, 0}; pg8::Sched S; S.init(NM, D / 256, 1, 0, 0, 0, G, bid);
+        EpiMerge E{WSP(bf16_t, S_SIGA), WSP(bf16_t, S_SIGB), WSP(bf16_t, WS_KT)}; pg8::gemm_phase(lds, g, S, E); PHASE_END
     GRID_BAR();
     PHASE_BEGIN(9) pg8::Gemm g{WSP(bf16_t, WS_KT), WSP(bf16_t, W_O), nullptr, nullptr, D, D, D, 0, 0}; pg8::Sched S; S.init(NM, D / 256, 1, 0, 0, 0, G, bid);
         EpiRes<0> E{XBF, XRES, SSQ, 1.0f}; pg8::gemm_phase(lds, g, S, E); PHASE_END
```

Result: faster. 1.713 ms (-4.2%).
